# Performance work log

Hardware: AMD Instinct MI355X
Metric: run time of the kernel (lower is better)

## Reference

```python
"""One inference step (prompt group + sample group) of a hybrid decoder trunk.

Layer (pre-RMSNorm, plain residual adds):
  h = RMSNorm(x)
  [u | q | k | v | o_gate | gk_lowrank | gate_a | gate_b] = h @ w_in   (single combined input projection)
  branch A: causal multi-scale pooling mixer (4 channel groups, trailing windows 2/4/8/16,
            cumulative-sum form, mean minus token, per-group linear map, per-channel scale) -> w_pool_proj -> D_MODEL
  branch B: gated linear attention (GLA), 4 heads, low-rank forget gate, chunked exact per-token recurrence,
            per-head RMSNorm, swish output gate -> w_gla_proj -> D_MODEL
  x = x + (sigmoid(gate_a) * A + sigmoid(gate_b) * B) @ w_out
  x = x + SwiGLU(RMSNorm(x))
Final RMSNorm. 16 learned meta tokens are prepended to each prompt sequence and dropped from y_prompt.

Inputs:
  x_prompt  (BATCH, SEQ, D_MODEL)            positions 16..SEQ+15 (meta tokens at 0..15)
  x_sample  (DEC_BATCH, DEC_SEQ, D_MODEL)    positions PAST_LEN..PAST_LEN+DEC_SEQ-1
  state_pool (DEPTH, DEC_BATCH, POOL_BUF, POOL_WIDTH)  last 15 pooling-branch input rows
  state_gla  (DEPTH, DEC_BATCH, GLA_HEADS, GLA_DK, GLA_DV)  GLA recurrent matrix state
  weights (per-layer ones carry a leading DEPTH axis)
Outputs (tuple):
  y_prompt          (BATCH, SEQ, D_MODEL)
  y_sample          (DEC_BATCH, DEC_SEQ, D_MODEL)
  pool_buf_prompt   (DEPTH, BATCH, POOL_BUF, POOL_WIDTH)
  gla_state_prompt  (DEPTH, BATCH, GLA_HEADS, GLA_DK, GLA_DV)
  pool_buf_sample   (DEPTH, DEC_BATCH, POOL_BUF, POOL_WIDTH)
  gla_state_sample  (DEPTH, DEC_BATCH, GLA_HEADS, GLA_DK, GLA_DV)
"""
import math
import jax, jax.numpy as jnp
from jax import lax
import numpy as np

D_MODEL = 1024
BATCH = 8
SEQ = 2048
DEPTH = 1
DEC_BATCH = 128
DEC_SEQ = 4
PAST_LEN = 16384

N_META = 16
POOL_WIDTH = D_MODEL // 2
POOL_WINDOWS = (2, 4, 8, 16)
POOL_GROUPS = len(POOL_WINDOWS)
POOL_GROUP_DIM = POOL_WIDTH // POOL_GROUPS
POOL_BUF = max(POOL_WINDOWS) - 1
GLA_HEADS = 4
GLA_WIDTH = D_MODEL // 2
GLA_DV = GLA_WIDTH // GLA_HEADS
GLA_DK = GLA_DV // 2
GLA_KW = GLA_HEADS * GLA_DK
GLA_GATE_RANK = 16
GLA_TAU = 16.0
GLA_CHUNK = 64
D_FF = -(-8 * D_MODEL // (3 * 256)) * 256
EPS = 1e-6

_IN_SIZES = (POOL_WIDTH, GLA_KW, GLA_KW, GLA_WIDTH, GLA_WIDTH, GLA_GATE_RANK, D_MODEL, D_MODEL)
IN_DIM = sum(_IN_SIZES)
IN_SPLIT_IDX = tuple(int(s) for s in np.cumsum(_IN_SIZES)[:-1])


def _rmsnorm(x, g):
    xf = x.astype(jnp.float32)
    y = xf * lax.rsqrt(jnp.mean(xf * xf, axis=-1, keepdims=True) + EPS)
    return (y * g.astype(jnp.float32)).astype(x.dtype)


def _pool_mix(u, buf, start_pos, w_group, scale):
    T = u.shape[1]
    ext = jnp.concatenate([buf.astype(u.dtype), u], axis=1)
    c = jnp.cumsum(ext.astype(jnp.float32), axis=1)
    c = jnp.pad(c, ((0, 0), (1, 0), (0, 0)))
    pos = start_pos + jnp.arange(T)
    uf = u.astype(jnp.float32)
    outs = []
    for gi, w in enumerate(POOL_WINDOWS):
        sl = slice(gi * POOL_GROUP_DIM, (gi + 1) * POOL_GROUP_DIM)
        hi = c[:, POOL_BUF + 1:POOL_BUF + 1 + T, sl]
        lo = c[:, POOL_BUF + 1 - w:POOL_BUF + 1 - w + T, sl]
        cnt = jnp.minimum(w, pos + 1).astype(jnp.float32)[None, :, None]
        outs.append((hi - lo) / cnt - uf[:, :, sl])
    pooled = jnp.stack(outs, axis=2).astype(u.dtype)
    mixed = jnp.einsum('btgc,gcd->btgd', pooled, w_group)
    out = mixed.reshape(u.shape) * scale
    return out, ext[:, -POOL_BUF:]


def _gla_segment(q, k, v, g, S, chunk):
    B, T, H, _ = q.shape
    n = T // chunk

    def to_chunks(a):
        return a.reshape(B, n, chunk, H, a.shape[-1]).transpose(1, 0, 3, 2, 4)

    mask = jnp.tril(jnp.ones((chunk, chunk), dtype=bool))

    def step(S, inp):
        qc, kc, vc, gc = inp
        b = jnp.cumsum(gc, axis=2)
        qe = qc * jnp.exp(b)
        ke = kc * jnp.exp(-b)
        att = jnp.where(mask, jnp.einsum('bhik,bhjk->bhij', qe, ke), 0.0)
        o = jnp.einsum('bhik,bhkv->bhiv', qe, S) + jnp.einsum('bhij,bhjv->bhiv', att, vc)
        b_last = b[:, :, -1:, :]
        S = jnp.exp(b_last[:, :, 0, :])[..., None] * S + jnp.einsum(
            'bhjk,bhjv->bhkv', kc * jnp.exp(b_last - b), vc)
        return S, o

    S, o = lax.scan(step, S, (to_chunks(q), to_chunks(k), to_chunks(v), to_chunks(g)))
    o = o.transpose(1, 0, 3, 2, 4).reshape(B, T, H, v.shape[-1])
    return o, S


def _gla(q, k, v, g, S, seg_lens):
    outs = []
    start = 0
    for L in seg_lens:
        chunk = math.gcd(L, GLA_CHUNK)
        sl = slice(start, start + L)
        o, S = _gla_segment(q[:, sl], k[:, sl], v[:, sl], g[:, sl], S, chunk)
        outs.append(o)
        start += L
    return jnp.concatenate(outs, axis=1), S


def _layer(x, pool_buf, gla_S, start_pos, seg_lens, g_mix, w_in, w_gk_up, b_gk,
           w_pool_group, pool_scale, w_pool_proj, g_gla_norm, w_gla_proj, w_out,
           g_ffn, w_ffn_in, w_ffn_out):
    B, T, _ = x.shape
    h = _rmsnorm(x, g_mix)
    u, q, k, v, og, zr, ga, gb = jnp.split(h @ w_in, IN_SPLIT_IDX, axis=-1)
    pool_out, new_buf = _pool_mix(u, pool_buf, start_pos, w_pool_group, pool_scale)
    y_a = pool_out @ w_pool_proj
    f32 = jnp.float32
    qh = q.reshape(B, T, GLA_HEADS, GLA_DK).astype(f32) * (GLA_DK ** -0.5)
    kh = k.reshape(B, T, GLA_HEADS, GLA_DK).astype(f32)
    vh = v.reshape(B, T, GLA_HEADS, GLA_DV).astype(f32)
    loga = jax.nn.log_sigmoid((zr @ w_gk_up + b_gk).astype(f32)) / GLA_TAU
    loga = loga.reshape(B, T, GLA_HEADS, GLA_DK)
    o, new_S = _gla(qh, kh, vh, loga, gla_S.astype(f32), seg_lens)
    o = o * lax.rsqrt(jnp.mean(o * o, axis=-1, keepdims=True) + EPS) * g_gla_norm.astype(f32)
    o = o * jax.nn.silu(og.reshape(B, T, GLA_HEADS, GLA_DV).astype(f32))
    y_b = o.reshape(B, T, GLA_WIDTH).astype(x.dtype) @ w_gla_proj
    merged = jax.nn.sigmoid(ga) * y_a + jax.nn.sigmoid(gb) * y_b
    x = x + merged @ w_out
    h2 = _rmsnorm(x, g_ffn)
    gate, up = jnp.split(h2 @ w_ffn_in, 2, axis=-1)
    x = x + (jax.nn.silu(gate) * up) @ w_ffn_out
    return x, new_buf, new_S.astype(x.dtype)


def setup_inputs(seed: int = 0) -> dict:
    key = jax.random.key(seed)
    ks = jax.random.split(key, 20)
    f32 = jnp.float32
    nrm = lambda k, s, sc: jax.random.normal(k, s, f32) * sc
    return {
        'x_prompt': nrm(ks[0], (BATCH, SEQ, D_MODEL), 1.0),
        'x_sample': nrm(ks[1], (DEC_BATCH, DEC_SEQ, D_MODEL), 1.0),
        'state_pool': nrm(ks[2], (DEPTH, DEC_BATCH, POOL_BUF, POOL_WIDTH), 1.0),
        'state_gla': nrm(ks[3], (DEPTH, DEC_BATCH, GLA_HEADS, GLA_DK, GLA_DV), 1.0),
        'meta_tokens': nrm(ks[4], (N_META, D_MODEL), 1.0),
        'g_mix': 1.0 + nrm(ks[5], (DEPTH, D_MODEL), 0.05),
        'w_in': nrm(ks[6], (DEPTH, D_MODEL, IN_DIM), D_MODEL ** -0.5),
        'w_gk_up': nrm(ks[7], (DEPTH, GLA_GATE_RANK, GLA_KW), GLA_GATE_RANK ** -0.5),
        'b_gk': nrm(ks[8], (DEPTH, GLA_KW), 0.01),
        'w_pool_group': nrm(ks[9], (DEPTH, POOL_GROUPS, POOL_GROUP_DIM, POOL_GROUP_DIM), POOL_GROUP_DIM ** -0.5),
        'pool_scale': 1.0 + nrm(ks[10], (DEPTH, POOL_WIDTH), 0.1),
        'w_pool_proj': nrm(ks[11], (DEPTH, POOL_WIDTH, D_MODEL), POOL_WIDTH ** -0.5),
        'g_gla_norm': 1.0 + nrm(ks[12], (DEPTH, GLA_DV), 0.05),
        'w_gla_proj': nrm(ks[13], (DEPTH, GLA_WIDTH, D_MODEL), GLA_WIDTH ** -0.5),
        'w_out': nrm(ks[14], (DEPTH, D_MODEL, D_MODEL), D_MODEL ** -0.5),
        'g_ffn': 1.0 + nrm(ks[15], (DEPTH, D_MODEL), 0.05),
        'w_ffn_in': nrm(ks[16], (DEPTH, D_MODEL, 2 * D_FF), D_MODEL ** -0.5),
        'w_ffn_out': nrm(ks[17], (DEPTH, D_FF, D_MODEL), D_FF ** -0.5),
        'g_final': 1.0 + nrm(ks[18], (D_MODEL,), 0.05),
    }


def reference(x_prompt, x_sample, state_pool, state_gla, meta_tokens, g_mix, w_in, w_gk_up,
              b_gk, w_pool_group, pool_scale, w_pool_proj, g_gla_norm, w_gla_proj, w_out,
              g_ffn, w_ffn_in, w_ffn_out, g_final):
    Bp, Tp, D = x_prompt.shape
    xp = jnp.concatenate(
        [jnp.broadcast_to(meta_tokens.astype(x_prompt.dtype)[None], (Bp, N_META, D)), x_prompt], axis=1)
    xs = x_sample
    zero_buf = jnp.zeros((Bp, POOL_BUF, POOL_WIDTH), x_prompt.dtype)
    zero_S = jnp.zeros((Bp, GLA_HEADS, GLA_DK, GLA_DV), jnp.float32)
    pool_p, gla_p, pool_s, gla_s = [], [], [], []
    for l in range(DEPTH):
        params = (g_mix[l], w_in[l], w_gk_up[l], b_gk[l], w_pool_group[l], pool_scale[l],
                  w_pool_proj[l], g_gla_norm[l], w_gla_proj[l], w_out[l], g_ffn[l],
                  w_ffn_in[l], w_ffn_out[l])
        xp, bp, sp = _layer(xp, zero_buf, zero_S, 0, (N_META, Tp), *params)
        xs, bs, ss = _layer(xs, state_pool[l], state_gla[l], PAST_LEN, (xs.shape[1],), *params)
        pool_p.append(bp)
        gla_p.append(sp)
        pool_s.append(bs)
        gla_s.append(ss)
    y_prompt = _rmsnorm(xp[:, N_META:], g_final)
    y_sample = _rmsnorm(xs, g_final)
    return (y_prompt, y_sample, jnp.stack(pool_p), jnp.stack(gla_p), jnp.stack(pool_s), jnp.stack(gla_s))
```

## Files before the change

### kernel.hip

```cpp
#include <hip/hip_runtime.h>
#include <hip/hip_cooperative_groups.h>
#include <cstdio>
#include <cstdint>
namespace cg = cooperative_groups;
namespace pg8 {
#define PG8_LAS __attribute__((address_space(3)))
typedef unsigned short bf16_t;
typedef short bf16x8 __attribute__((ext_vector_type(8)));
typedef float f32x4 __attribute__((ext_vector_type(4)));
typedef unsigned u32x4 __attribute__((ext_vector_type(4)));
constexpr int BM = 256, BK = 64, HALF = 128, HTB = HALF * BK * 2  , STAGE_BYTES = 8 * HTB, NXCD = 8, WGM = 8;

__host__ __device__ __forceinline__ int lds_byte(int r, int c) { const int st = (r >> 4) * 2 + (c >> 5), rr = r & 15, cc = c & 31, ob = rr * 64 + cc * 2; return st * 1024 + (ob ^ (((ob >> 9) & 1) << 5)); }
__host__ __device__ __forceinline__ void stage_rc(int b, int& R, int& C) { const int st = b / 1024, sb = b % 1024, swz = sb ^ (((sb >> 9) & 1) << 5); R = (st >> 1) * 16 + swz / 64; C = (st & 1) * 32 + (swz % 64) / 2; }
__host__ __device__ __forceinline__ int perm32(int rho) { const int n = rho >> 4, i = rho & 15; return 8 * (i >> 2) + 4 * n + (i & 3); }

struct Unit { int pm, pn, k0; };
struct Gemm { const bf16_t* A; const bf16_t* Bt; int ld, K; };

struct StaticOrder {
    int nM, nN, nwg, G, c;
    __host__ __device__ void init(int M, int N, int G_, int c_) { nM = M / BM; nN = N / BM; nwg = nM * nN; G = G_; c = c_; }
    __host__ __device__ bool next(int i, Unit& u) const {
        const long L = (long)i * G + c; if (L >= nwg) return false;
        int wgid = (int)L; { const int q = nwg / NXCD, r = nwg % NXCD, xcd = wgid % NXCD, off = wgid / NXCD; wgid = (xcd < r ? xcd * (q + 1) : r * (q + 1) + (xcd - r) * q) + off; }
        const int nig = WGM * nN, gid = wgid / nig, fm = gid * WGM, gsz = (nM - fm) < WGM ? (nM - fm) : WGM;
        u.pm = fm + ((wgid % nig) % gsz); u.pn = (wgid % nig) / gsz; u.k0 = 0; return true;
    }
    __device__ __forceinline__ void a_ready(const Unit&) const {}
    __device__ __forceinline__ void done(const Unit&) const {}
};

__device__ __forceinline__ unsigned cvt_pk_bf16(float lo, float hi) { unsigned r; asm volatile("v_cvt_pk_bf16_f32 %0, %1, %2" : "=v"(r) : "v"(lo), "v"(hi)); return r; }
typedef float f32x2 __attribute__((ext_vector_type(2)));
__device__ __forceinline__ f32x2 gelu_pk(f32x2 v) {
    const f32x2 av = __builtin_elementwise_abs(v), d = av * 0.2316418882f + 1.0f;
    f32x2 t; t.x = __builtin_amdgcn_rcpf(d.x); t.y = __builtin_amdgcn_rcpf(d.y);
    f32x2 q = t * 0.5307027145f + (-0.7265760135f); q = q * t + 0.7107068705f; q = q * t + (-0.142248368f); q = q * t + 0.127414796f; q = q * t;
    const f32x2 s = (v * v) * (-0.72134752044f);
    f32x2 e; e.x = __builtin_amdgcn_exp2f(s.x); e.y = __builtin_amdgcn_exp2f(s.y);
    const f32x2 m = v * (q * e), r = v - m;
    f32x2 o; o.x = v.x < 0.f ? m.x : r.x; o.y = v.y < 0.f ? m.y : r.y; return o;
}

template <int ACT  > struct EpiBf16 {
    static constexpr bool PERM = true, AFTER_DRAIN = false; static_assert(ACT == 0 || ACT == 1, "EpiBf16: ACT is 0 (none) or 1 (gelu_pk)");
    bf16_t* O; int ldc; const float* bias; int split_cols; size_t split_stride; float scale0;
    __device__ __forceinline__ void operator()(const f32x4 (&acc)[2][2][4][2], const Unit& u, int wr, int wc, int fr, int fq) const {
        const int row0 = u.pm * BM + wr * 64 + fr; int colt = u.pn * BM; bf16_t* base = O;
        float sc = 1.f; if (split_cols) { const int t = colt / split_cols; base += (size_t)t * split_stride; colt -= t * split_cols; if (t == 0) sc = scale0; }
        const int col0 = colt + wc * 32 + 8 * fq, bcol0 = u.pn * BM + wc * 32 + 8 * fq;
        f32x4 bv[2][2];
#pragma unroll
        for (int bj = 0; bj < 2; ++bj)
#pragma unroll
            for (int n = 0; n < 2; ++n) bv[bj][n] = bias ? *(const f32x4*)(bias + bcol0 + bj * HALF + 4 * n) : (f32x4){0.f, 0.f, 0.f, 0.f};
#pragma unroll
        for (int ai = 0; ai < 2; ++ai)
#pragma unroll
            for (int m = 0; m < 4; ++m) { bf16_t* rowp = base + (size_t)(row0 + ai * HALF + m * 16) * ldc + col0;
#pragma unroll
                for (int bj = 0; bj < 2; ++bj) { f32x4 v0 = acc[ai][bj][m][0] + bv[bj][0], v1 = acc[ai][bj][m][1] + bv[bj][1];
                    if (ACT == 1) { f32x2 a = gelu_pk((f32x2){v0[0], v0[1]}), b = gelu_pk((f32x2){v0[2], v0[3]}), c = gelu_pk((f32x2){v1[0], v1[1]}), d = gelu_pk((f32x2){v1[2], v1[3]});
                        v0 = (f32x4){a.x, a.y, b.x, b.y}; v1 = (f32x4){c.x, c.y, d.x, d.y}; }
                    v0 = v0 * sc; v1 = v1 * sc; u32x4 w; w.x = cvt_pk_bf16(v0[0], v0[1]); w.y = cvt_pk_bf16(v0[2], v0[3]); w.z = cvt_pk_bf16(v1[0], v1[1]); w.w = cvt_pk_bf16(v1[2], v1[3]);
                    *(u32x4*)(rowp + bj * HALF) = w; } }
    }
};
constexpr int R_SAMPLE = 16384, R_META = 16896, R_END = 17024, MP = 17152, M2 = 16896, DM = 1024, NMT = MP / 256;
constexpr float RMS_EPS = 1e-6f;
typedef unsigned u32x2 __attribute__((ext_vector_type(2)));
__device__ __forceinline__ float bflo(unsigned w) { return __uint_as_float(w << 16); }
__device__ __forceinline__ float bfhi(unsigned w) { return __uint_as_float(w & 0xffff0000u); }
__device__ __forceinline__ float bf2f(bf16_t h) { return __uint_as_float((unsigned)h << 16); }
__device__ __forceinline__ float sigm(float x) { return __builtin_amdgcn_rcpf(1.f + __expf(-x)); }
struct RowMap { const float* xp; const float* xs; const float* meta; float* out; float* xscr; };
__device__ __forceinline__ const float* xrow_ptr(const RowMap& R, int r) {
    if (r < R_SAMPLE) return R.xp + (size_t)r * DM;
    if (r < R_META) return R.xs + (size_t)(r - R_SAMPLE) * DM;
    if (r < R_END) return R.meta + (size_t)((r - R_META) & 15) * DM;
    return nullptr;
}
__device__ __forceinline__ float* orow_ptr(const RowMap& R, int r) {
    if (r < M2) return R.out + (size_t)r * DM;
    return R.xscr + (size_t)(r - M2) * DM;
}

struct EpiMerge {
    static constexpr bool PERM = true, AFTER_DRAIN = false;
    const bf16_t* P; bf16_t* MG;
    __device__ __forceinline__ void operator()(const f32x4 (&acc)[2][2][4][2], const Unit& u, int wr, int wc, int fr, int fq) const {
        const int which = u.pm >= NMT ? 1 : 0; const int pm = u.pm - NMT * which, pn = u.pn - 4 * which;
        const int row0 = pm * BM + wr * 64 + fr, col0 = pn * BM + wc * 32 + 8 * fq;
        const bf16_t* gbase = P + 2048 + which * 1024;
#pragma unroll
        for (int ai = 0; ai < 2; ++ai)
#pragma unroll
            for (int m = 0; m < 4; ++m) { const size_t r = (size_t)(row0 + ai * HALF + m * 16);
#pragma unroll
                for (int bj = 0; bj < 2; ++bj) { const int c = col0 + bj * HALF;
                    const u32x4 gw = *(const u32x4*)(gbase + r * 4096 + c);
                    const f32x4 v0 = acc[ai][bj][m][0], v1 = acc[ai][bj][m][1];
                    float o0 = v0[0] * sigm(bflo(gw.x)), o1 = v0[1] * sigm(bfhi(gw.x)), o2 = v0[2] * sigm(bflo(gw.y)), o3 = v0[3] * sigm(bfhi(gw.y));
                    float o4 = v1[0] * sigm(bflo(gw.z)), o5 = v1[1] * sigm(bfhi(gw.z)), o6 = v1[2] * sigm(bflo(gw.w)), o7 = v1[3] * sigm(bfhi(gw.w));
                    bf16_t* dst = MG + r * 1024 + c;
                    if (which) { const u32x4 ow = *(const u32x4*)dst;
                        o0 += bflo(ow.x); o1 += bfhi(ow.x); o2 += bflo(ow.y); o3 += bfhi(ow.y); o4 += bflo(ow.z); o5 += bfhi(ow.z); o6 += bflo(ow.w); o7 += bfhi(ow.w); }
                    u32x4 w; w.x = cvt_pk_bf16(o0, o1); w.y = cvt_pk_bf16(o2, o3); w.z = cvt_pk_bf16(o4, o5); w.w = cvt_pk_bf16(o6, o7);
                    *(u32x4*)dst = w; } }
    }
};
struct EpiRes1 {
    static constexpr bool PERM = false, AFTER_DRAIN = false;
    RowMap R; bf16_t* X1B; float* SSP;
    __device__ __forceinline__ void operator()(const f32x4 (&acc)[2][2][4][2], const Unit& u, int wr, int wc, int fr, int fq) const {
        const int col0 = u.pn * BM + wc * 32 + 4 * fq;
#pragma unroll
        for (int ai = 0; ai < 2; ++ai)
#pragma unroll
            for (int m = 0; m < 4; ++m) { const int r = u.pm * BM + ai * HALF + wr * 64 + m * 16 + fr;
                const float* xr = xrow_ptr(R, r); float* orow = orow_ptr(R, r); float ss = 0.f;
#pragma unroll
                for (int bj = 0; bj < 2; ++bj)
#pragma unroll
                    for (int n = 0; n < 2; ++n) { const int c = col0 + bj * HALF + n * 16;
                        f32x4 v = acc[ai][bj][m][n]; if (xr) v += *(const f32x4*)(xr + c);
                        *(f32x4*)(orow + c) = v; ss += (v[0] * v[0] + v[1] * v[1]) + (v[2] * v[2] + v[3] * v[3]);
                        u32x2 w; w.x = cvt_pk_bf16(v[0], v[1]); w.y = cvt_pk_bf16(v[2], v[3]); *(u32x2*)(X1B + (size_t)r * DM + c) = w; }
                ss += __shfl_xor(ss, 16); ss += __shfl_xor(ss, 32);
                if (fq == 0) SSP[(size_t)r * 16 + u.pn * 4 + wc] = ss;
                if (m & 1) asm volatile("" ::: "memory"); }
    }
};
struct EpiSwiglu {
    static constexpr bool PERM = true, AFTER_DRAIN = false;
    const float* SSP; bf16_t* ACT; int ldact;
    __device__ __forceinline__ void operator()(const f32x4 (&acc)[2][2][4][2], const Unit& u, int wr, int wc, int fr, int fq) const {
        const int col0 = u.pn * HALF + wc * 32 + 8 * fq;
#pragma unroll
        for (int ai = 0; ai < 2; ++ai)
#pragma unroll
            for (int m = 0; m < 4; ++m) { const int r = u.pm * BM + ai * HALF + wr * 64 + m * 16 + fr;
                const f32x4* sp = (const f32x4*)(SSP + (size_t)r * 16); const f32x4 s0 = sp[0], s1 = sp[1], s2 = sp[2], s3 = sp[3];
                const float tot = (((s0[0] + s0[1]) + (s0[2] + s0[3])) + ((s1[0] + s1[1]) + (s1[2] + s1[3]))) + (((s2[0] + s2[1]) + (s2[2] + s2[3])) + ((s3[0] + s3[1]) + (s3[2] + s3[3])));
                const float rstd = rsqrtf(tot * (1.f / DM) + RMS_EPS);
                float o[8];
#pragma unroll
                for (int n = 0; n < 2; ++n)
#pragma unroll
                    for (int j = 0; j < 4; ++j) { const float g = acc[ai][0][m][n][j] * rstd, up = acc[ai][1][m][n][j] * rstd; o[n * 4 + j] = g * sigm(g) * up; }
                u32x4 w; w.x = cvt_pk_bf16(o[0], o[1]); w.y = cvt_pk_bf16(o[2], o[3]); w.z = cvt_pk_bf16(o[4], o[5]); w.w = cvt_pk_bf16(o[6], o[7]);
                *(u32x4*)(ACT + (size_t)r * ldact + col0) = w; }
    }
};
struct EpiRes2 {
    static constexpr bool PERM = false, AFTER_DRAIN = false;
    RowMap R;
    __device__ __forceinline__ void operator()(const f32x4 (&acc)[2][2][4][2], const Unit& u, int wr, int wc, int fr, int fq) const {
        const int col0 = u.pn * BM + wc * 32 + 4 * fq;
#pragma unroll
        for (int ai = 0; ai < 2; ++ai)
#pragma unroll
            for (int m = 0; m < 4; ++m) { const int r = u.pm * BM + ai * HALF + wr * 64 + m * 16 + fr;
                float* orow = orow_ptr(R, r);
#pragma unroll
                for (int bj = 0; bj < 2; ++bj)
#pragma unroll
                    for (int n = 0; n < 2; ++n) { const int c = col0 + bj * HALF + n * 16;
                        const f32x4 v = acc[ai][bj][m][n] + *(const f32x4*)(orow + c); *(f32x4*)(orow + c) = v; }
                if (m & 1) asm volatile("" ::: "memory"); }
    }
};
constexpr int NSPLIT = 11, KSPLIT = 256;
struct EpiPart {
    static constexpr bool PERM = false, AFTER_DRAIN = false;
    float* PART;
    __device__ __forceinline__ void operator()(const f32x4 (&acc)[2][2][4][2], const Unit& u, int wr, int wc, int fr, int fq) const {
        const int col0 = u.pn * BM + wc * 32 + 4 * fq; float* pb = PART + (size_t)(u.k0 / KSPLIT) * 512 * DM;
#pragma unroll
        for (int ai = 0; ai < 2; ++ai)
#pragma unroll
            for (int m = 0; m < 4; ++m) { const int r = u.pm * BM + ai * HALF + wr * 64 + m * 16 + fr - R_SAMPLE;
#pragma unroll
                for (int bj = 0; bj < 2; ++bj)
#pragma unroll
                    for (int n = 0; n < 2; ++n) *(f32x4*)(pb + (size_t)r * DM + col0 + bj * HALF + n * 16) = acc[ai][bj][m][n]; }
    }
};
struct PairOrder {
    StaticOrder base;
    __device__ void init(int G_, int c_) { base.init(M2, DM, G_, c_); }
    __device__ bool next(int i, Unit& u) const { if (!base.next(i >> 1, u)) return false; if (i & 1) { u.pm += NMT; u.pn += 4; } return true; }
    __device__ __forceinline__ void a_ready(const Unit&) const {}
    __device__ __forceinline__ void done(const Unit&) const {}
};
struct MiniOrder {
    int G, c;
    __device__ bool next(int i, Unit& u) const { const int L = i * G + c; if (L >= 8 * NSPLIT) return false; const int tile = L / NSPLIT, sp = L - tile * NSPLIT; u.pm = 64 + (tile >> 2); u.pn = tile & 3; u.k0 = sp * KSPLIT; return true; }
    __device__ __forceinline__ void a_ready(const Unit&) const {}
    __device__ __forceinline__ void done(const Unit&) const {}
};
template <class Epi, class Sched, bool ALIGN_EPI = false, bool SP2 = false>
__device__ __forceinline__ void gemm_phase(PG8_LAS unsigned char* lds, const Gemm g, const Sched& S, const Epi& E) {
    const int tid = threadIdx.x, wid = __builtin_amdgcn_readfirstlane(tid >> 6), lane = tid & 63, wr = wid >> 2, wc = wid & 3, fr = lane & 15, fq = lane >> 4;
    const int LD = g.ld, nt = g.K / BK;
    unsigned voffA[2], voffB[2];
#pragma unroll
    for (int i = 0; i < 2; ++i) { int R, C; stage_rc(tid * 16 + i * 8192, R, C); const int Rb = Epi::PERM ? ((R & ~31) + perm32(R & 31)) : R;
        voffA[i] = (unsigned)(R * LD + C) * 2u; voffB[i] = (unsigned)(Rb * LD + C) * 2u; }
    const size_t kstep = (size_t)(BK * 2);
    const size_t hstep = (size_t)HALF * LD * 2;
    const size_t tstep = 2 * hstep;
    const unsigned ldsw = (unsigned)wid * 1024u;
    const int aoff = lds_byte(wr * 64 + fr, fq * 8), boff = lds_byte(wc * 32 + fr, fq * 8);
#define PG8_SA(b, h) (((b) * 2 + (h)) * HTB)
#define PG8_SB(b, h) ((4 + (b) * 2 + (h)) * HTB)
#define PG8_STAGE(bufoff, gbase, voff) do { _Pragma("unroll") for (int _i = 0; _i < 2; ++_i) \
        __builtin_amdgcn_global_load_lds((const unsigned*)((const char*)(gbase) + (voff)[_i]), (PG8_LAS unsigned*)(lds + (bufoff) + ldsw + _i * 8192), 16, 0, 0); } while (0)
#define PG8_LDA(dst, b, h) do { _Pragma("unroll") for (int m = 0; m < 4; ++m) _Pragma("unroll") for (int k = 0; k < 2; ++k) dst[m][k] = *(const PG8_LAS bf16x8*)(lds + PG8_SA(b, h) + aoff + m * 2048 + k * 1024); } while (0)
#define PG8_LDB(dst, b, h) do { _Pragma("unroll") for (int n = 0; n < 2; ++n) _Pragma("unroll") for (int k = 0; k < 2; ++k) dst[n][k] = *(const PG8_LAS bf16x8*)(lds + PG8_SB(b, h) + boff + n * 2048 + k * 1024); } while (0)
#define PG8_MMA(ai, bj, At, Bt) do { __builtin_amdgcn_s_setprio(1); _Pragma("unroll") for (int m = 0; m < 4; ++m) _Pragma("unroll") for (int n = 0; n < 2; ++n) _Pragma("unroll") for (int k = 0; k < 2; ++k) \
        acc[ai][bj][m][n] = __builtin_amdgcn_mfma_f32_16x16x32_bf16(Bt[n][k], At[m][k], acc[ai][bj][m][n], 0, 0, 0); __builtin_amdgcn_s_setprio(0); } while (0)
#define PG8_WAIT_V(n) asm volatile("s_waitcnt vmcnt(" #n ")" ::: "memory")
#define PG8_WAIT_L(n) asm volatile("s_waitcnt lgkmcnt(" #n ")" ::: "memory")
#define PG8_BAR __builtin_amdgcn_s_barrier()
#define PG8_SCHED __builtin_amdgcn_sched_barrier(0)
    Unit cur, nxt; int ui = 0;
    if (!S.next(0, cur)) return;
    f32x4 acc[2][2][4][2];
#pragma unroll
    for (int a = 0; a < 2; ++a)
#pragma unroll
        for (int b = 0; b < 2; ++b)
#pragma unroll
            for (int m = 0; m < 4; ++m)
#pragma unroll
                for (int n = 0; n < 2; ++n) acc[a][b][m][n] = (f32x4){0.f, 0.f, 0.f, 0.f};
    bf16x8 At[4][2], B0[2][2], B1[2][2];
    const char* cA = (const char*)g.A + (size_t)cur.pm * tstep + (size_t)cur.k0 * 2; const char* cB = (const char*)g.Bt + (size_t)cur.pn * tstep + (size_t)cur.k0 * 2;
    S.a_ready(cur);
    if constexpr (SP2) {
        PG8_STAGE(PG8_SB(0, 0), cB, voffB); PG8_STAGE(PG8_SB(0, 1), cB + hstep, voffB); PG8_STAGE(PG8_SA(0, 0), cA, voffA); PG8_STAGE(PG8_SA(0, 1), cA + hstep, voffA);
        if (wr == 1) PG8_BAR;
        PG8_WAIT_V(2); PG8_BAR;
        PG8_STAGE(PG8_SB(1, 0), cB + kstep, voffB); PG8_STAGE(PG8_SA(1, 0), cA + kstep, voffA); PG8_STAGE(PG8_SB(1, 1), cB + hstep + kstep, voffB);
        PG8_WAIT_V(6); PG8_BAR;
    } else {
        PG8_STAGE(PG8_SB(0, 0), cB, voffB); PG8_STAGE(PG8_SA(0, 0), cA, voffA); PG8_STAGE(PG8_SB(0, 1), cB + hstep, voffB); PG8_STAGE(PG8_SA(0, 1), cA + hstep, voffA);
        if (wr == 1) PG8_BAR;
        PG8_WAIT_V(4); PG8_BAR;
        PG8_STAGE(PG8_SB(1, 0), cB + kstep, voffB); PG8_STAGE(PG8_SA(1, 0), cA + kstep, voffA); PG8_STAGE(PG8_SB(1, 1), cB + hstep + kstep, voffB);
        PG8_WAIT_V(6); PG8_BAR;
    }
    for (;;) {
        const bool has_next = S.next(ui + 1, nxt);
        const char* nA = has_next ? (const char*)g.A + (size_t)nxt.pm * tstep + (size_t)nxt.k0 * 2 : cA; const char* nB = has_next ? (const char*)g.Bt + (size_t)nxt.pn * tstep + (size_t)nxt.k0 * 2 : cB;
        for (int t = 0; t < nt; t += 2) {
            const bool last = (t == nt - 2);
            const char* a1 = cA + (size_t)(t + 1) * kstep;
            const char* a2 = last ? nA : cA + (size_t)(t + 2) * kstep; const char* b2 = last ? nB : cB + (size_t)(t + 2) * kstep;
            const char* a3 = a2 + kstep; const char* b3 = b2 + kstep;
            if (last && has_next) S.a_ready(nxt);
            if constexpr (SP2) {
            PG8_LDB(B0, 0, 0); PG8_LDB(B1, 0, 1); PG8_SCHED; PG8_LDA(At, 0, 0); PG8_STAGE(PG8_SA(1, 1), a1 + hstep, voffA);
            PG8_WAIT_V(8); PG8_WAIT_L(0); PG8_BAR; PG8_MMA(0, 0, At, B0); PG8_MMA(0, 1, At, B1); PG8_BAR; PG8_SCHED;
            PG8_LDA(At, 0, 1); PG8_STAGE(PG8_SB(0, 0), b2, voffB); PG8_STAGE(PG8_SB(0, 1), b2 + hstep, voffB); PG8_STAGE(PG8_SA(0, 0), a2, voffA);
            PG8_WAIT_V(8); PG8_WAIT_L(0); PG8_BAR; PG8_MMA(1, 0, At, B0); PG8_MMA(1, 1, At, B1); PG8_BAR; PG8_SCHED;
            PG8_LDB(B0, 1, 0); PG8_LDB(B1, 1, 1); PG8_SCHED; PG8_LDA(At, 1, 0); PG8_STAGE(PG8_SA(0, 1), a2 + hstep, voffA);
            PG8_WAIT_V(8); PG8_WAIT_L(0); PG8_BAR; PG8_MMA(0, 0, At, B0); PG8_MMA(0, 1, At, B1); PG8_BAR; PG8_SCHED;
            PG8_LDA(At, 1, 1); PG8_STAGE(PG8_SB(1, 0), b3, voffB); PG8_STAGE(PG8_SB(1, 1), b3 + hstep, voffB); PG8_STAGE(PG8_SA(1, 0), a3, voffA);
            PG8_WAIT_V(8); PG8_WAIT_L(0); PG8_BAR; PG8_MMA(1, 0, At, B0); PG8_MMA(1, 1, At, B1); PG8_BAR; PG8_SCHED;
            } else {
            PG8_LDB(B0, 0, 0); PG8_SCHED; PG8_LDA(At, 0, 0); PG8_STAGE(PG8_SA(1, 1), a1 + hstep, voffA);
            PG8_WAIT_L(8); PG8_BAR; PG8_WAIT_L(0); PG8_MMA(0, 0, At, B0); PG8_BAR; PG8_SCHED;
            PG8_LDB(B1, 0, 1); PG8_STAGE(PG8_SB(0, 0), b2, voffB);
            PG8_BAR; PG8_WAIT_L(0); PG8_MMA(0, 1, At, B1); PG8_BAR;
            PG8_LDA(At, 0, 1); PG8_STAGE(PG8_SA(0, 0), a2, voffA);
            PG8_BAR; PG8_WAIT_L(0); PG8_MMA(1, 0, At, B0); PG8_BAR; PG8_SCHED;
            PG8_STAGE(PG8_SB(0, 1), b2 + hstep, voffB);
            PG8_WAIT_V(6); PG8_BAR; PG8_MMA(1, 1, At, B1); PG8_BAR;
            PG8_LDB(B0, 1, 0); PG8_SCHED; PG8_LDA(At, 1, 0); PG8_STAGE(PG8_SA(0, 1), a2 + hstep, voffA);
            PG8_WAIT_L(8); PG8_BAR; PG8_WAIT_L(0); PG8_MMA(0, 0, At, B0); PG8_BAR; PG8_SCHED;
            PG8_LDB(B1, 1, 1); PG8_STAGE(PG8_SB(1, 0), b3, voffB);
            PG8_BAR; PG8_WAIT_L(0); PG8_MMA(0, 1, At, B1); PG8_BAR;
            PG8_LDA(At, 1, 1); PG8_STAGE(PG8_SA(1, 0), a3, voffA);
            PG8_BAR; PG8_WAIT_L(0); PG8_MMA(1, 0, At, B0); PG8_BAR; PG8_SCHED;
            PG8_STAGE(PG8_SB(1, 1), b3 + hstep, voffB);
            PG8_WAIT_V(6); PG8_BAR; PG8_MMA(1, 1, At, B1); PG8_BAR;
            }
        }
        if constexpr (ALIGN_EPI) { if (wr == 0) PG8_BAR; }
        if constexpr (!Epi::AFTER_DRAIN) { E(acc, cur, wr, wc, fr, fq); S.done(cur); }
        if (!has_next) break;
#pragma unroll
        for (int a = 0; a < 2; ++a)
#pragma unroll
            for (int b = 0; b < 2; ++b)
#pragma unroll
                for (int m = 0; m < 4; ++m)
#pragma unroll
                    for (int n = 0; n < 2; ++n) acc[a][b][m][n] = (f32x4){0.f, 0.f, 0.f, 0.f};
        cur = nxt; cA = nA; cB = nB; ++ui;
        if constexpr (ALIGN_EPI) { if (wr == 1) PG8_BAR; }
    }
    PG8_WAIT_V(0);
    if constexpr (!ALIGN_EPI) { if (wr == 0) PG8_BAR; }
    PG8_BAR;
    if constexpr (Epi::AFTER_DRAIN) { E.fused(acc, cur, wr, wc, fr, fq, lds, wid, lane); S.done(cur); }
#undef PG8_SA
#undef PG8_SB
#undef PG8_STAGE
#undef PG8_LDA
#undef PG8_LDB
#undef PG8_MMA
#undef PG8_WAIT_V
#undef PG8_WAIT_L
#undef PG8_BAR
#undef PG8_SCHED
}
}
#define LAS __attribute__((address_space(3)))
typedef unsigned short bf16;
typedef unsigned v4u __attribute__((ext_vector_type(4)));
typedef unsigned v2u __attribute__((ext_vector_type(2)));
typedef float f32x4 __attribute__((ext_vector_type(4)));
typedef short bf16x8 __attribute__((ext_vector_type(8)));
using pg8::R_META; using pg8::R_SAMPLE; using pg8::R_END; using pg8::MP; using pg8::M2; using pg8::DM; using pg8::NMT; using pg8::RMS_EPS;
using pg8::bf2f; using pg8::bflo; using pg8::bfhi; using pg8::sigm; using pg8::cvt_pk_bf16;
constexpr int NWAVES = 8, NTHREADS = 512;
constexpr int FF = 2816, NIN = 4096, INDIM = 4112, NBH = 32, NCH = 33, NITEM = NBH * NCH;
constexpr size_t MiB = 1u << 20;
constexpr size_t WS_CTL = 0, CTL_ZERO_BYTES = 16384;
constexpr size_t WS_WIN = 1 * MiB, WS_WCOMB = 9 * MiB, WS_WGP = 10 * MiB, WS_WOUT = 11 * MiB, WS_WFI = 13 * MiB, WS_WFO = 24 * MiB;
constexpr size_t WS_ZR = 30 * MiB;
constexpr size_t WS_XN = 32 * MiB;
constexpr size_t WS_P = 66 * MiB;
constexpr size_t WS_X1B = 160 * MiB;
constexpr size_t WS_QE = 200 * MiB, WS_KE = 209 * MiB;
constexpr size_t WS_POOLED = 218 * MiB, WS_OB = WS_POOLED + (size_t)MP * 512 * 2;
constexpr size_t WS_XS = 252 * MiB;
constexpr size_t WS_SSP1 = 253 * MiB, WS_SSP2 = 254 * MiB + MiB / 2;
constexpr size_t WS_END = 256 * MiB;
static_assert(WS_WCOMB + 1024 * 512 * 2 == WS_WGP && WS_OB + (size_t)MP * 512 * 2 <= WS_XS && WS_P + (size_t)MP * 2816 * 2 <= WS_X1B && WS_X1B + (size_t)MP * 1024 * 2 <= WS_QE, "ws map");
static_assert(WS_XN + (size_t)pg8::NSPLIT * 512 * 1024 * 4 <= WS_P, "PART");
static_assert(WS_P + (size_t)MP * 4096 * 2 <= WS_QE && WS_XN + (size_t)MP * 1024 * 2 <= WS_P && WS_SSP1 + (size_t)MP * 64 <= WS_SSP2 && WS_SSP2 + (size_t)MP * 64 <= WS_END && WS_WFO + 1024 * 2816 * 2 <= WS_ZR, "ws map 2");
constexpr size_t O_YP = 0, O_YS = 16777216, O_PBP = 17301504, O_GSP = 17362944, O_PBS = 17625088, O_GSS = 18608128, O_TOTAL = 22802432;
constexpr size_t OS_UT = 0;
constexpr size_t OS_SINT = 40 * MiB / 4;
constexpr size_t OS_DD = 60 * MiB / 4;
static_assert((size_t)NITEM * 8192 <= OS_SINT && OS_SINT + (size_t)NITEM * 8192 / 2 <= OS_DD && OS_DD + NITEM * 64 <= O_YS, "d_out scratch");
constexpr int WAVE_LDS = 18432, MISC_OFF = NWAVES * WAVE_LDS, LDS_BYTES = MISC_OFF + 256;
static_assert(LDS_BYTES >= pg8::STAGE_BYTES && LDS_BYTES >= 1024 * 80, "lds");

__device__ __forceinline__ unsigned f2bf(float f) { unsigned u = __builtin_bit_cast(unsigned, f); return (u + 0x7fffu + ((u >> 16) & 1u)) >> 16; }
__device__ __forceinline__ float wave_sum(float v) {
#pragma unroll
    for (int o = 1; o < 64; o <<= 1) v += __shfl_xor(v, o);
    return v;
}
__device__ __forceinline__ float logsig(float z) { return fminf(z, 0.f) - __logf(1.f + __expf(-fabsf(z))); }

#define XB_TMO      128
#define XB_XCNT(j)  (256  + 64 * (j))
#define XB_XSUB(j)  (1280 + 64 * (j))
#define XB_XGEN(j)  (2304 + 64 * (j))
#define XB_TOP      3328
#define XB_TOPGEN   3392
#define XCD_BAR_WORDS 3456
#define XB_SPIN_CAP (1u << 18)

__device__ __forceinline__ unsigned xb_ld(unsigned* p)              { return __hip_atomic_load(p, __ATOMIC_RELAXED, __HIP_MEMORY_SCOPE_AGENT); }
__device__ __forceinline__ unsigned xb_add(unsigned* p, unsigned v) { return __hip_atomic_fetch_add(p, v, __ATOMIC_RELAXED, __HIP_MEMORY_SCOPE_AGENT); }
__device__ __forceinline__ unsigned xb_xcc_id() { return (unsigned)__builtin_amdgcn_s_getreg((3 << 11) | 20) & 0xFu; }
#define XB_SPIN(cond, bar) do { unsigned _sp = 0; while (cond) { __builtin_amdgcn_s_sleep(1); \
    if ((++_sp & 255u) == 0u) { if (xb_ld(&(bar)[XB_TMO])) break; if (_sp > XB_SPIN_CAP) { atomicAdd(&(bar)[XB_TMO], 1u); break; } } } } while (0)

struct XcdBarrier {
    unsigned* bar; unsigned x;
    volatile LAS unsigned* st;
};

__device__ __forceinline__ XcdBarrier xcd_barrier_post(unsigned* bar, volatile LAS unsigned* st) {
    XcdBarrier b; b.bar = bar; b.x = xb_xcc_id(); b.st = st;
    if (threadIdx.x == 0) (void)xb_add(&bar[XB_XCNT(b.x)], 1u);
    return b;
}
__device__ __forceinline__ void xcd_barrier_complete(unsigned* bar, unsigned x, unsigned& nloc, unsigned& nx) {
    const unsigned G = gridDim.x * gridDim.y * gridDim.z;
    unsigned sum, cnt, mine, sp = 0u;
    for (;;) {
        sum = 0u; cnt = 0u; mine = 0u;
#pragma unroll
        for (unsigned j = 0; j < 16; ++j) { const unsigned c = xb_ld(&bar[XB_XCNT(j)]); sum += c; cnt += (c > 0u) ? 1u : 0u; mine = (j == x) ? c : mine; }
        if (sum == G) break;
        __builtin_amdgcn_s_sleep(1);
        if ((++sp & 255u) == 0u) { if (xb_ld(&bar[XB_TMO])) break; if (sp > XB_SPIN_CAP) { atomicAdd(&bar[XB_TMO], 1u); break; } }
    }
    nloc = mine > 0u ? mine : 1u; nx = cnt > 0u ? cnt : 1u;
}

__device__ __forceinline__ void xcd_barrier(const XcdBarrier& b) {
    asm volatile("s_waitcnt vmcnt(0)" ::: "memory");
    __syncthreads();
    if (threadIdx.x == 0) {
        unsigned* bar = b.bar;
        __builtin_amdgcn_s_waitcnt(0);
        unsigned nloc = b.st[0], nx = b.st[1];
        if (nloc == 0u) { xcd_barrier_complete(bar, b.x, nloc, nx); b.st[0] = nloc; b.st[1] = nx; }
        const unsigned old = xb_add(&bar[XB_XSUB(b.x)], 1u);
        const unsigned gen = old / nloc;
        if (old + 1u == (gen + 1u) * nloc) {
            __builtin_amdgcn_fence(__ATOMIC_RELEASE, "agent");
            asm volatile("s_waitcnt vmcnt(0)" ::: "memory");
            const unsigned og = xb_add(&bar[XB_TOP], 1u);
            const unsigned tg = og / nx;
            if (og + 1u == (tg + 1u) * nx) xb_add(&bar[XB_TOPGEN], 1u);
            else XB_SPIN(xb_ld(&bar[XB_TOPGEN]) == tg, bar);
            __builtin_amdgcn_fence(__ATOMIC_ACQUIRE, "agent");
            xb_add(&bar[XB_XGEN(b.x)], 1u);
            asm volatile("s_waitcnt vmcnt(0)" ::: "memory");
        } else {
            XB_SPIN(xb_ld(&bar[XB_XGEN(b.x)]) == gen, bar);
            __builtin_amdgcn_fence(__ATOMIC_ACQUIRE, "agent");
            asm volatile("s_waitcnt vmcnt(0)" ::: "memory");
        }
    }
    __syncthreads();
}

struct Args { const float* in[19]; float* out; unsigned char* ws; };

__device__ __forceinline__ void tr_item(const float* W, int ldw, bf16* WT, int K, int k0, int nsrc0, int ndst0, const float* kscale, LAS float* scr, int lane) {
    float tv[32];
#pragma unroll
    for (int i = 0; i < 32; ++i) { const int kk = 2 * i + (lane >> 5); tv[i] = W[(size_t)(k0 + kk) * ldw + nsrc0 + (lane & 31)]; }
#pragma unroll
    for (int i = 0; i < 32; ++i) { const int kk = 2 * i + (lane >> 5); float v = tv[i]; if (kscale) v *= kscale[k0 + kk]; scr[kk * 33 + (lane & 31)] = v; }
    asm volatile("s_waitcnt lgkmcnt(0)" ::: "memory");
    const int c = lane & 7;
#pragma unroll
    for (int j = 0; j < 4; ++j) { const int n = (lane >> 3) + 8 * j; const LAS float* s = scr + (8 * c) * 33 + n;
        v4u o; o.x = cvt_pk_bf16(s[0 * 33], s[1 * 33]); o.y = cvt_pk_bf16(s[2 * 33], s[3 * 33]); o.z = cvt_pk_bf16(s[4 * 33], s[5 * 33]); o.w = cvt_pk_bf16(s[6 * 33], s[7 * 33]);
        *(v4u*)(WT + (size_t)(ndst0 + n) * K + k0 + 8 * c) = o; }
    asm volatile("s_waitcnt lgkmcnt(0)" ::: "memory");
}

struct GateCol { float w[16]; float bias; };
__device__ __forceinline__ float gate_logdecay(const GateCol& gc, const float* ZR, int row) {
    const f32x4* zp = (const f32x4*)(ZR + (size_t)row * 16); const f32x4 a = zp[0], b = zp[1], c = zp[2], d = zp[3];
    float z = gc.bias;
    z += a[0] * gc.w[0]; z += a[1] * gc.w[1]; z += a[2] * gc.w[2]; z += a[3] * gc.w[3];
    z += b[0] * gc.w[4]; z += b[1] * gc.w[5]; z += b[2] * gc.w[6]; z += b[3] * gc.w[7];
    z += c[0] * gc.w[8]; z += c[1] * gc.w[9]; z += c[2] * gc.w[10]; z += c[3] * gc.w[11];
    z += d[0] * gc.w[12]; z += d[1] * gc.w[13]; z += d[2] * gc.w[14]; z += d[3] * gc.w[15];
    return logsig(z) * (1.f / 16.f);
}

template <int CTRL, int ROWMASK> __device__ __forceinline__ float dpp_add(float v) {
    const int t = __builtin_amdgcn_update_dpp(0, __builtin_bit_cast(int, v), CTRL, ROWMASK, 0xf, false);
    return v + __builtin_bit_cast(float, t);
}
__device__ __forceinline__ float scan_incl(float v) {
    v = dpp_add<0x111, 0xf>(v); v = dpp_add<0x112, 0xf>(v); v = dpp_add<0x114, 0xf>(v); v = dpp_add<0x118, 0xf>(v);
    v = dpp_add<0x142, 0xa>(v); v = dpp_add<0x143, 0xc>(v);
    return v;
}
__device__ __forceinline__ float lane_bcast(float v, int l) { return __builtin_bit_cast(float, __builtin_amdgcn_readlane(__builtin_bit_cast(int, v), l)); }
__device__ __forceinline__ void gla_a_item(int it, LAS unsigned char* wl, int lane, const bf16* P, const float* ZR, const float* w_gk_up, const float* b_gk,
                                           bf16* QE, bf16* KE, float* UT, float* DDp) {
    const int vh = it & 1, item = it >> 1, c = item % NCH, bh = item / NCH, b = bh >> 2, h = bh & 3;
    const int base = c == 0 ? R_META + b * 16 : b * 2048 + (c - 1) * 64, ntok = c == 0 ? 16 : 64;
    LAS unsigned char* kdt = wl; LAS unsigned char* vs = wl + 9216;
    const bool valid = lane < ntok; const size_t row = (size_t)(base + (valid ? lane : 0));
#pragma unroll
    for (int i = 0; i < 8; ++i) { const int rr = (lane >> 3) + 8 * i, ch = lane & 7; v4u val = (v4u){0u, 0u, 0u, 0u};
        if (rr < ntok) val = *(const v4u*)(P + (size_t)(base + rr) * NIN + 1024 + h * 128 + vh * 64 + ch * 8);
        *(LAS v4u*)(vs + rr * 144 + ch * 16) = val; }
    f32x4 zr[4];
#pragma unroll
    for (int i = 0; i < 4; ++i) zr[i] = *(const f32x4*)(ZR + row * 16 + 4 * i);
    float wreg[16];
#pragma unroll
    for (int o = 0; o < 16; ++o) wreg[o] = w_gk_up[o * 256 + h * 64 + lane];
    const float breg = b_gk[h * 64 + lane];
    const bf16* srow = P + row * NIN + (vh == 0 ? 512 : 768) + h * 64;
    const bf16* krow = P + row * NIN + 768 + h * 64;
    bf16* dst = (vh == 0 ? QE : KE) + row * 256 + h * 64;
    v4u kn = *(const v4u*)krow, sn = *(const v4u*)srow;
#pragma unroll 1
    for (int i = 0; i < 8; ++i) {
        const v4u kc = kn, scv = sn;
        if (i < 7) { kn = *(const v4u*)(krow + 8 * (i + 1)); sn = *(const v4u*)(srow + 8 * (i + 1)); }
        unsigned outw[4];
#pragma unroll
        for (int e2 = 0; e2 < 4; ++e2) { float ov[2];
#pragma unroll
            for (int t = 0; t < 2; ++t) { const int kd = 8 * i + 2 * e2 + t;
                float z = lane_bcast(breg, kd);
#pragma unroll
                for (int o = 0; o < 16; ++o) z += zr[o >> 2][o & 3] * lane_bcast(wreg[o], kd);
                const float g = valid ? logsig(z) * (1.f / 16.f) : 0.f;
                const float bc = scan_incl(g);
                const float blast = lane_bcast(bc, 63);
                const float kv = valid ? (t ? bfhi(kc[e2]) : bflo(kc[e2])) : 0.f, sv = t ? bfhi(scv[e2]) : bflo(scv[e2]);
                ov[t] = vh == 0 ? sv * 0.125f * __expf(bc) : sv * __expf(-bc);
                *(LAS unsigned short*)(kdt + kd * 144 + lane * 2) = (unsigned short)f2bf(kv * __expf(blast - bc));
                if (vh == 0 && lane == 0) DDp[item * 64 + kd] = __expf(blast); }
            outw[e2] = cvt_pk_bf16(ov[0], ov[1]); }
        if (valid) *(v4u*)(dst + 8 * i) = (v4u){outw[0], outw[1], outw[2], outw[3]};
    }
    const int n = lane & 15, quad = lane >> 4;
    bf16x8 bv[2][4];
#pragma unroll
    for (int p = 0; p < 2; ++p)
#pragma unroll
        for (int vt = 0; vt < 4; ++vt) {
#pragma unroll
            for (int e = 0; e < 8; ++e) bv[p][vt][e] = (short)*(const LAS unsigned short*)(vs + (p * 32 + quad * 8 + e) * 144 + (vt * 16 + n) * 2); }
#pragma unroll
    for (int kt = 0; kt < 4; ++kt) {
        const bf16x8 a0 = *(const LAS bf16x8*)(kdt + (kt * 16 + n) * 144 + (quad * 8) * 2), a1 = *(const LAS bf16x8*)(kdt + (kt * 16 + n) * 144 + (32 + quad * 8) * 2);
#pragma unroll
        for (int vt = 0; vt < 4; ++vt) { f32x4 acc = (f32x4){0.f, 0.f, 0.f, 0.f};
            acc = __builtin_amdgcn_mfma_f32_16x16x32_bf16(a0, bv[0][vt], acc, 0, 0, 0); acc = __builtin_amdgcn_mfma_f32_16x16x32_bf16(a1, bv[1][vt], acc, 0, 0, 0);
            const int v = vh * 64 + vt * 16 + n;
            *(f32x4*)(UT + ((size_t)item * 128 + v) * 64 + kt * 16 + quad * 4) = acc; }
    }
    asm volatile("s_waitcnt lgkmcnt(0)" ::: "memory");
}

__device__ __forceinline__ void gla_sample_item(int it, LAS unsigned char* wl, int lane, const bf16* P, const float* ZR, const float* w_gk_up, const float* b_gk,
                                                const float* state_in, float* state_out, const float* g_gla_norm, bf16* OB) {
    const int sb = it >> 2, h = it & 3, base = R_SAMPLE + sb * 4;
    LAS float* qs = (LAS float*)wl; LAS float* ks = qs + 256; LAS float* ds = ks + 256;
    GateCol gc;
#pragma unroll
    for (int r = 0; r < 16; ++r) gc.w[r] = w_gk_up[r * 256 + h * 64 + lane];
    gc.bias = b_gk[h * 64 + lane];
    float bcum[4], qv[4], kv[4]; float bc = 0.f;
#pragma unroll
    for (int j = 0; j < 4; ++j) { bc += gate_logdecay(gc, ZR, base + j); bcum[j] = bc;
        qv[j] = bf2f(P[(size_t)(base + j) * NIN + 512 + h * 64 + lane]); kv[j] = bf2f(P[(size_t)(base + j) * NIN + 768 + h * 64 + lane]); }
    float qe[4], ke[4];
#pragma unroll
    for (int j = 0; j < 4; ++j) { qe[j] = qv[j] * 0.125f * __expf(bcum[j]); ke[j] = kv[j] * __expf(-bcum[j]);
        qs[j * 64 + lane] = qe[j]; ks[j * 64 + lane] = kv[j] * __expf(bcum[3] - bcum[j]); }
    ds[lane] = __expf(bcum[3]);
    float att[4][4];
#pragma unroll
    for (int i = 0; i < 4; ++i)
#pragma unroll
        for (int j = 0; j < 4; ++j) att[i][j] = (j <= i) ? wave_sum(qe[i] * ke[j]) : 0.f;
    asm volatile("s_waitcnt lgkmcnt(0)" ::: "memory");
    float vv[4][2];
#pragma unroll
    for (int j = 0; j < 4; ++j) { vv[j][0] = bf2f(P[(size_t)(base + j) * NIN + 1024 + h * 128 + lane]); vv[j][1] = bf2f(P[(size_t)(base + j) * NIN + 1024 + h * 128 + 64 + lane]); }
    float o[4][2];
#pragma unroll
    for (int i = 0; i < 4; ++i) { o[i][0] = 0.f; o[i][1] = 0.f; }
    const float* sin_ = state_in + (size_t)it * 8192; float* sout = state_out + (size_t)it * 8192;
#pragma unroll 16
    for (int kd = 0; kd < 64; ++kd) {
        const float s0 = sin_[kd * 128 + lane], s1 = sin_[kd * 128 + 64 + lane];
        const float dk = ds[kd];
        float n0 = dk * s0, n1 = dk * s1;
#pragma unroll
        for (int i = 0; i < 4; ++i) { const float q = qs[i * 64 + kd], k = ks[i * 64 + kd]; o[i][0] += q * s0; o[i][1] += q * s1; n0 += k * vv[i][0]; n1 += k * vv[i][1]; }
        sout[kd * 128 + lane] = n0; sout[kd * 128 + 64 + lane] = n1;
    }
    const float gn0 = g_gla_norm[lane], gn1 = g_gla_norm[64 + lane];
#pragma unroll
    for (int i = 0; i < 4; ++i) {
#pragma unroll
        for (int j = 0; j < 4; ++j) if (j <= i) { o[i][0] += att[i][j] * vv[j][0]; o[i][1] += att[i][j] * vv[j][1]; }
        const float ss = wave_sum(o[i][0] * o[i][0] + o[i][1] * o[i][1]); const float rstd = rsqrtf(ss * (1.f / 128.f) + RMS_EPS);
        const float g0 = bf2f(P[(size_t)(base + i) * NIN + 1536 + h * 128 + lane]), g1 = bf2f(P[(size_t)(base + i) * NIN + 1536 + h * 128 + 64 + lane]);
        OB[(size_t)(base + i) * 512 + h * 128 + lane] = (bf16)f2bf(o[i][0] * rstd * gn0 * g0 * sigm(g0));
        OB[(size_t)(base + i) * 512 + h * 128 + 64 + lane] = (bf16)f2bf(o[i][1] * rstd * gn1 * g1 * sigm(g1));
    }
    asm volatile("s_waitcnt lgkmcnt(0)" ::: "memory");
}

__device__ __forceinline__ void ld8(const bf16* p, float (&v)[8]) { const v4u w = *(const v4u*)p; v[0] = bflo(w.x); v[1] = bfhi(w.x); v[2] = bflo(w.y); v[3] = bfhi(w.y); v[4] = bflo(w.z); v[5] = bfhi(w.z); v[6] = bflo(w.w); v[7] = bfhi(w.w); }
__device__ __forceinline__ void ld8f(const float* p, float (&v)[8]) { const f32x4 a = *(const f32x4*)p, b = *(const f32x4*)(p + 4); v[0] = a[0]; v[1] = a[1]; v[2] = a[2]; v[3] = a[3]; v[4] = b[0]; v[5] = b[1]; v[6] = b[2]; v[7] = b[3]; }
__device__ __forceinline__ void st8f(float* p, const float (&v)[8]) { *(f32x4*)p = (f32x4){v[0], v[1], v[2], v[3]}; *(f32x4*)(p + 4) = (f32x4){v[4], v[5], v[6], v[7]}; }
__device__ __forceinline__ void pool_item(int r, int lane, const bf16* P, const float* state_pool, bf16* POOLED, bf16* OB, float* out) {
    const int c0 = lane * 8, w = 2 << (lane >> 4);
    if (r >= R_END) { *(v4u*)(POOLED + (size_t)r * 512 + c0) = (v4u){0u, 0u, 0u, 0u}; *(v4u*)(OB + (size_t)r * 512 + c0) = (v4u){0u, 0u, 0u, 0u}; return; }
    float u[8], s[8]; ld8(P + (size_t)r * NIN + c0, u);
#pragma unroll
    for (int e = 0; e < 8; ++e) s[e] = u[e];
    float cnt = (float)w;
    if (r < R_SAMPLE) { const int b = r >> 11, t = r & 2047;
#pragma unroll
        for (int d = 1; d < 16; ++d) { const int tp = t - d; const int row = tp >= 0 ? r - d : R_META + b * 16 + 16 + tp; float x[8];
            if (d < w) { ld8(P + (size_t)row * NIN + c0, x);
#pragma unroll
                for (int e = 0; e < 8; ++e) s[e] += x[e]; } }
        if (t >= 2033) st8f(out + O_PBP + ((size_t)(b * 15 + (t - 2033))) * 512 + c0, u);
    } else if (r < R_META) { const int sb = (r - R_SAMPLE) >> 2, st = (r - R_SAMPLE) & 3;
#pragma unroll
        for (int d = 1; d < 16; ++d) { const int tp = st - d; float x[8];
            if (d < w) { if (tp >= 0) ld8(P + (size_t)(r - d) * NIN + c0, x); else ld8f(state_pool + ((size_t)sb * 15 + 15 + tp) * 512 + c0, x);
#pragma unroll
                for (int e = 0; e < 8; ++e) s[e] += x[e]; } }
        st8f(out + O_PBS + ((size_t)sb * 15 + 11 + st) * 512 + c0, u);
        if (st == 0) for (int k = 0; k < 11; ++k) { float x[8]; ld8f(state_pool + ((size_t)sb * 15 + 4 + k) * 512 + c0, x); st8f(out + O_PBS + ((size_t)sb * 15 + k) * 512 + c0, x); }
    } else { const int i = (r - R_META) & 15;
#pragma unroll
        for (int d = 1; d < 16; ++d) { float x[8];
            if (d < w && i - d >= 0) { ld8(P + (size_t)(r - d) * NIN + c0, x);
#pragma unroll
                for (int e = 0; e < 8; ++e) s[e] += x[e]; } }
        cnt = (float)(w < i + 1 ? w : i + 1);
    }
    const float inv = 1.f / cnt;
    v4u o; o.x = cvt_pk_bf16(s[0] * inv - u[0], s[1] * inv - u[1]); o.y = cvt_pk_bf16(s[2] * inv - u[2], s[3] * inv - u[3]);
    o.z = cvt_pk_bf16(s[4] * inv - u[4], s[5] * inv - u[5]); o.w = cvt_pk_bf16(s[6] * inv - u[6], s[7] * inv - u[7]);
    *(v4u*)(POOLED + (size_t)r * 512 + c0) = o;
}

template <int IH>
__device__ __forceinline__ void gla_c_item(int item, LAS unsigned char* wl, int lane, const bf16* P, const bf16* QE, const bf16* KE, const bf16* SINT, const float* g_gla_norm, bf16* OB) {
    const int c = item % NCH, bh = item / NCH, b = bh >> 2, h = bh & 3;
    const int base = c == 0 ? R_META + b * 16 : b * 2048 + (c - 1) * 64, ntok = c == 0 ? 16 : 64;
    const int n = lane & 15, quad = lane >> 4;
#pragma unroll
    for (int i = 0; i < 16; ++i) { const int row = (lane >> 4) + 4 * i, ch = lane & 15; v4u val = (v4u){0u, 0u, 0u, 0u};
        if (row < ntok) val = *(const v4u*)(P + (size_t)(base + row) * NIN + 1024 + h * 128 + ch * 8);
        *(LAS v4u*)(wl + row * 272 + ch * 16) = val; }
    bf16x8 qf[2][2];
#pragma unroll
    for (int li = 0; li < 2; ++li)
#pragma unroll
        for (int p = 0; p < 2; ++p) qf[li][p] = *(const bf16x8*)(QE + (size_t)(base + (2 * IH + li) * 16 + n) * 256 + h * 64 + p * 32 + quad * 8);
    constexpr int NJT = 2 * IH + 2;
    bf16x8 kf[NJT][2];
#pragma unroll
    for (int jt = 0; jt < NJT; ++jt)
#pragma unroll
        for (int p = 0; p < 2; ++p) kf[jt][p] = *(const bf16x8*)(KE + (size_t)(base + jt * 16 + n) * 256 + h * 64 + p * 32 + quad * 8);
    v4u af[2][IH + 1];
#pragma unroll
    for (int li = 0; li < 2; ++li) { const int itile = 2 * IH + li;
        f32x4 t[2 * IH + 2];
#pragma unroll
        for (int jt = 0; jt < 2 * IH + 2; ++jt) { f32x4 s = (f32x4){0.f, 0.f, 0.f, 0.f};
            if (jt <= itile) { s = __builtin_amdgcn_mfma_f32_16x16x32_bf16(kf[jt][0], qf[li][0], s, 0, 0, 0); s = __builtin_amdgcn_mfma_f32_16x16x32_bf16(kf[jt][1], qf[li][1], s, 0, 0, 0);
                if (jt == itile) {
#pragma unroll
                    for (int jj = 0; jj < 4; ++jj) if (quad * 4 + jj > n) s[jj] = 0.f; } }
            t[jt] = s; }
#pragma unroll
        for (int p = 0; p <= IH; ++p) { v4u a; a.x = cvt_pk_bf16(t[2 * p][0], t[2 * p][1]); a.y = cvt_pk_bf16(t[2 * p][2], t[2 * p][3]); a.z = cvt_pk_bf16(t[2 * p + 1][0], t[2 * p + 1][1]); a.w = cvt_pk_bf16(t[2 * p + 1][2], t[2 * p + 1][3]); af[li][p] = a; }
    }
    f32x4 acc[2][8];
#pragma unroll
    for (int li = 0; li < 2; ++li)
#pragma unroll
        for (int vt = 0; vt < 8; ++vt) acc[li][vt] = (f32x4){0.f, 0.f, 0.f, 0.f};
#pragma unroll
    for (int p = 0; p <= IH; ++p)
#pragma unroll
        for (int vt = 0; vt < 8; ++vt) { bf16x8 bvf;
#pragma unroll
            for (int e = 0; e < 8; ++e) { const int j = 32 * p + (e >> 2) * 16 + quad * 4 + (e & 3); bvf[e] = (short)*(const LAS unsigned short*)(wl + j * 272 + (vt * 16 + n) * 2); }
#pragma unroll
            for (int li = 0; li < 2; ++li) acc[li][vt] = __builtin_amdgcn_mfma_f32_16x16x32_bf16(__builtin_bit_cast(bf16x8, af[li][p]), bvf, acc[li][vt], 0, 0, 0); }
#pragma unroll
    for (int p = 0; p < 2; ++p)
#pragma unroll
        for (int vt = 0; vt < 8; ++vt) { const bf16x8 sf = *(const bf16x8*)(SINT + ((size_t)item * 128 + vt * 16 + n) * 64 + p * 32 + quad * 8);
#pragma unroll
            for (int li = 0; li < 2; ++li) acc[li][vt] = __builtin_amdgcn_mfma_f32_16x16x32_bf16(qf[li][p], sf, acc[li][vt], 0, 0, 0); }
#pragma unroll
    for (int li = 0; li < 2; ++li) { float ss[4] = {0.f, 0.f, 0.f, 0.f};
#pragma unroll
        for (int vt = 0; vt < 8; ++vt)
#pragma unroll
            for (int jj = 0; jj < 4; ++jj) ss[jj] += acc[li][vt][jj] * acc[li][vt][jj];
#pragma unroll
        for (int jj = 0; jj < 4; ++jj) { float s = ss[jj]; s += __shfl_xor(s, 1); s += __shfl_xor(s, 2); s += __shfl_xor(s, 4); s += __shfl_xor(s, 8);
            const float rstd = rsqrtf(s * (1.f / 128.f) + RMS_EPS); const int il = (2 * IH + li) * 16 + quad * 4 + jj;
            if (il < ntok) { const size_t row = (size_t)(base + il);
#pragma unroll
                for (int vt = 0; vt < 8; ++vt) { const int v = vt * 16 + n; const float og = bf2f(P[row * NIN + 1536 + h * 128 + v]);
                    OB[row * 512 + h * 128 + v] = (bf16)f2bf(acc[li][vt][jj] * rstd * g_gla_norm[v] * og * sigm(og)); } } }
    }
    asm volatile("s_waitcnt lgkmcnt(0)" ::: "memory");
}

__global__ void __launch_bounds__(NTHREADS, 2) mega_fwd(Args args) {
    extern __shared__ __attribute__((aligned(16))) unsigned char lds_raw[];
    LAS unsigned char* lds = (LAS unsigned char*)lds_raw;
    const int tid = threadIdx.x, lane = tid & 63, wave = __builtin_amdgcn_readfirstlane(tid >> 6);
    const int G = gridDim.x, gw = blockIdx.x * NWAVES + wave, NGW = G * NWAVES;
    LAS unsigned char* wl = lds + wave * WAVE_LDS;
    unsigned char* ws = args.ws; float* out = args.out;
    const float *x_prompt = args.in[0], *x_sample = args.in[1], *state_pool = args.in[2], *state_gla = args.in[3], *meta_tokens = args.in[4], *g_mix = args.in[5], *w_in = args.in[6], *w_gk_up = args.in[7], *b_gk = args.in[8],
                *w_pool_group = args.in[9], *pool_scale = args.in[10], *w_pool_proj = args.in[11], *g_gla_norm = args.in[12], *w_gla_proj = args.in[13], *w_out = args.in[14], *g_ffn = args.in[15], *w_ffn_in = args.in[16],
                *w_ffn_out = args.in[17], *g_final = args.in[18];
    bf16 *WinT = (bf16*)(ws + WS_WIN), *WcombT = (bf16*)(ws + WS_WCOMB), *WgpT = (bf16*)(ws + WS_WGP), *WoutT = (bf16*)(ws + WS_WOUT), *WfiT = (bf16*)(ws + WS_WFI), *WfoT = (bf16*)(ws + WS_WFO);
    float* ZR = (float*)(ws + WS_ZR); bf16* XN = (bf16*)(ws + WS_XN); bf16* MG = XN; bf16* P = (bf16*)(ws + WS_P); bf16* ACT = P; bf16* X1B = (bf16*)(ws + WS_X1B);
    bf16 *QE = (bf16*)(ws + WS_QE), *KE = (bf16*)(ws + WS_KE), *POOLED = (bf16*)(ws + WS_POOLED), *OB = (bf16*)(ws + WS_OB);
    float *XS = (float*)(ws + WS_XS), *SSP1 = (float*)(ws + WS_SSP1); float* PART = (float*)(ws + WS_XN);
    float* UT = out + OS_UT; bf16* SINT = (bf16*)(out + OS_SINT); float* DDp = out + OS_DD;
    const pg8::RowMap RM{x_prompt, x_sample, meta_tokens, out, XS};
    if (tid < 64) *(volatile LAS unsigned*)(lds + MISC_OFF + tid * 4) = 0u;
    __syncthreads();
    const XcdBarrier bar = xcd_barrier_post((unsigned*)(ws + WS_CTL), (volatile LAS unsigned*)(lds + MISC_OFF));
#define GRID_SYNC() xcd_barrier(bar)
#ifndef PROBE_MASK
#define PROBE_MASK 0
#endif
#define NREP(k) (((PROBE_MASK >> (k)) & 1) ? 2 : 1)

    for (int rep = 0; rep < NREP(0); ++rep) {
        LAS float* scr = (LAS float*)wl;
        constexpr int I_IN = 16 * 128, I_GP = 8 * 32, I_OUT = 16 * 32, I_FI = 16 * 176, I_FO = 44 * 32, I_ALL = I_IN + I_GP + I_OUT + I_FI + I_FO;
        for (int it = gw; it < I_ALL; it += NGW) {
            int r = it;
            if (r < I_IN) { const int kb = r / 128, n0 = (r % 128) * 32; tr_item(w_in, INDIM, WinT, 1024, kb * 64, n0 + (n0 >= 2048 ? 16 : 0), n0, nullptr, scr, lane); continue; } r -= I_IN;
            if (r < I_GP) { const int kb = r / 32, n0 = (r % 32) * 32; tr_item(w_gla_proj, 1024, WgpT, 512, kb * 64, n0, n0, nullptr, scr, lane); continue; } r -= I_GP;
            if (r < I_OUT) { const int kb = r / 32, n0 = (r % 32) * 32; tr_item(w_out, 1024, WoutT, 1024, kb * 64, n0, n0, nullptr, scr, lane); continue; } r -= I_OUT;
            if (r < I_FI) { const int kb = r / 176, n0 = (r % 176) * 32; const int pn = n0 >> 8, wi = n0 & 255; const int src = wi < 128 ? 128 * pn + wi : FF + 128 * pn + (wi - 128);
                tr_item(w_ffn_in, 2 * FF, WfiT, 1024, kb * 64, src, n0, g_ffn, scr, lane); continue; } r -= I_FI;
            { const int kb = r / 32, n0 = (r % 32) * 32; tr_item(w_ffn_out, 1024, WfoT, FF, kb * 64, n0, n0, nullptr, scr, lane); }
        }
        for (int idx = blockIdx.x * NTHREADS + tid; idx < 128 * 1024; idx += G * NTHREADS) {
            const int gq = __builtin_amdgcn_readfirstlane(idx >> 10), n = idx & 1023, g = gq >> 5;
            const float* wg = w_pool_group + (size_t)gq * 4 * 128; const float* sc = pool_scale + g * 128; const float* wp = w_pool_proj + (size_t)(g * 128) * 1024 + n;
            float a0 = 0.f, a1 = 0.f, a2 = 0.f, a3 = 0.f;
#pragma unroll 16
            for (int d = 0; d < 128; ++d) { const float t = sc[d] * wp[(size_t)d * 1024]; a0 += wg[d] * t; a1 += wg[128 + d] * t; a2 += wg[256 + d] * t; a3 += wg[384 + d] * t; }
            *(v2u*)(WcombT + (size_t)n * 512 + gq * 4) = (v2u){cvt_pk_bf16(a0, a1), cvt_pk_bf16(a2, a3)};
        }
        __syncthreads();
        for (int idx = tid; idx < 1024 * 16; idx += NTHREADS) { const int k = idx >> 4, o = idx & 15; *(LAS float*)(lds + k * 80 + o * 4) = w_in[(size_t)k * INDIM + 2048 + o]; }
        __syncthreads();
        float gm[16];
#pragma unroll
        for (int i = 0; i < 16; ++i) gm[i] = g_mix[lane + 64 * i];
        float xn[16];
        { const float* xr0 = pg8::xrow_ptr(RM, gw);
#pragma unroll
          for (int i = 0; i < 16; ++i) xn[i] = xr0 ? xr0[lane + 64 * i] : 0.f; }
        for (int r = gw; r < MP; r += NGW) {
            float x[16]; float ss = 0.f;
#pragma unroll
            for (int i = 0; i < 16; ++i) { x[i] = xn[i]; ss += x[i] * x[i]; }
            { const int rn = r + NGW; const float* xr1 = rn < MP ? pg8::xrow_ptr(RM, rn) : nullptr;
#pragma unroll
              for (int i = 0; i < 16; ++i) xn[i] = xr1 ? xr1[lane + 64 * i] : 0.f; }
            const float rstd = rsqrtf(wave_sum(ss) * (1.f / DM) + RMS_EPS);
            f32x4 z0 = (f32x4){0.f, 0.f, 0.f, 0.f}, z1 = z0, z2 = z0, z3 = z0;
#pragma unroll
            for (int i = 0; i < 16; ++i) { const float hv = x[i] * rstd * gm[i]; XN[(size_t)r * DM + lane + 64 * i] = (bf16)f2bf(hv);
                const LAS f32x4* wz = (const LAS f32x4*)(lds + (lane + 64 * i) * 80);
                z0 += hv * wz[0]; z1 += hv * wz[1]; z2 += hv * wz[2]; z3 += hv * wz[3];
                if (i & 1) __builtin_amdgcn_sched_barrier(0); }
            float zv = 0.f;
#pragma unroll
            for (int o = 0; o < 4; ++o) { const float a = wave_sum(z0[o]), b = wave_sum(z1[o]), c = wave_sum(z2[o]), d = wave_sum(z3[o]);
                zv = lane == o ? a : zv; zv = lane == 4 + o ? b : zv; zv = lane == 8 + o ? c : zv; zv = lane == 12 + o ? d : zv; }
            if (lane < 16) ZR[(size_t)r * 16 + lane] = zv;
        }
    }
    GRID_SYNC();
    for (int rep = 0; rep < NREP(1); ++rep) {
        pg8::Gemm g{XN, WinT, 1024, 1024}; pg8::StaticOrder S; S.init(MP, NIN, G, (int)blockIdx.x);
        pg8::EpiBf16<0> E{P, NIN, nullptr, 0, 0, 1.f};
        pg8::gemm_phase<pg8::EpiBf16<0>, pg8::StaticOrder, true, true>(lds, g, S, E);
    }
    GRID_SYNC();
    for (int rep = 0; rep < NREP(2); ++rep) {
        constexpr int N_A = 2 * NITEM, N_S = 512, N_ALL = N_A + N_S + MP;
        for (int it = gw; it < N_ALL; it += NGW) {
            if (it < N_A) gla_a_item(it, wl, lane, P, ZR, w_gk_up, b_gk, QE, KE, UT, DDp);
            else if (it < N_A + N_S) gla_sample_item(it - N_A, wl, lane, P, ZR, w_gk_up, b_gk, state_gla, out + O_GSS, g_gla_norm, OB);
            else pool_item(it - N_A - N_S, lane, P, state_pool, POOLED, OB, out);
        }
    }
    GRID_SYNC();
    for (int rep = 0; rep < NREP(3); ++rep)
    for (int e = blockIdx.x * NTHREADS + tid; e < NBH * 8192; e += G * NTHREADS) {
        const int bh = e >> 13, rem = e & 8191, v = rem >> 6, kd = rem & 63;
        float S = 0.f;
#pragma unroll 11
        for (int c = 0; c < NCH; ++c) { const size_t item = (size_t)bh * NCH + c;
            SINT[(item * 128 + v) * 64 + kd] = (bf16)f2bf(S);
            S = DDp[item * 64 + kd] * S + UT[(item * 128 + v) * 64 + kd]; }
        out[O_GSP + ((size_t)bh * 64 + kd) * 128 + v] = S;
    }
    GRID_SYNC();
    for (int rep = 0; rep < NREP(4); ++rep) {
        constexpr int N_C = 2 * NITEM;
        for (int it = gw; it < N_C; it += NGW) { const int item = it >> 1;
            if ((it & 1) == 0) gla_c_item<0>(item, wl, lane, P, QE, KE, SINT, g_gla_norm, OB);
            else if (item % NCH != 0) gla_c_item<1>(item, wl, lane, P, QE, KE, SINT, g_gla_norm, OB); }
    }
    GRID_SYNC();
    for (int rep = 0; rep < NREP(5); ++rep) {
        pg8::Gemm g{POOLED, WcombT, 512, 512}; pg8::PairOrder S; S.init(G, (int)blockIdx.x);
        pg8::EpiMerge E{P, MG};
        pg8::gemm_phase<pg8::EpiMerge, pg8::PairOrder, true, true>(lds, g, S, E);
    }
    GRID_SYNC();
    for (int rep = 0; rep < NREP(6); ++rep) {
        pg8::Gemm g{MG, WoutT, 1024, 1024}; pg8::StaticOrder S; S.init(M2, DM, G, (int)blockIdx.x);
        pg8::EpiRes1 E{RM, X1B, SSP1};
        pg8::gemm_phase<pg8::EpiRes1, pg8::StaticOrder, true, true>(lds, g, S, E);
    }
    GRID_SYNC();
    for (int rep = 0; rep < NREP(7); ++rep) {
        pg8::Gemm g{X1B, WfiT, 1024, 1024}; pg8::StaticOrder S; S.init(M2, 2 * FF, G, (int)blockIdx.x);
        pg8::EpiSwiglu E{SSP1, ACT, FF};
        pg8::gemm_phase<pg8::EpiSwiglu, pg8::StaticOrder, true, true>(lds, g, S, E);
    }
    GRID_SYNC();
    {
        pg8::Gemm g{ACT, WfoT, FF, FF}; pg8::StaticOrder S; S.init(R_SAMPLE, DM, G, (int)blockIdx.x);
        pg8::EpiRes2 E{RM};
        pg8::gemm_phase<pg8::EpiRes2, pg8::StaticOrder, true, true>(lds, g, S, E);
        pg8::Gemm g2{ACT, WfoT, FF, pg8::KSPLIT}; pg8::MiniOrder S2{G, (int)blockIdx.x};
        pg8::EpiPart E2{PART};
        pg8::gemm_phase<pg8::EpiPart, pg8::MiniOrder, true, true>(lds, g2, S2, E2);
    }
    GRID_SYNC();
    {
        f32x4 gf[4];
#pragma unroll
        for (int j = 0; j < 4; ++j) gf[j] = *(const f32x4*)(g_final + 4 * lane + 256 * j);
        for (int r0 = gw; r0 < M2; r0 += 2 * NGW) {
            f32x4 v[2][4];
#pragma unroll
            for (int q = 0; q < 2; ++q) { const int r = r0 + q * NGW;
                if (r < M2) {
#pragma unroll
                    for (int j = 0; j < 4; ++j) { v[q][j] = *(const f32x4*)(out + (size_t)r * DM + 4 * lane + 256 * j);
                        if (r >= R_SAMPLE) for (int sp = 0; sp < pg8::NSPLIT; ++sp) v[q][j] += *(const f32x4*)(PART + ((size_t)sp * 512 + (r - R_SAMPLE)) * DM + 4 * lane + 256 * j); } } }
#pragma unroll
            for (int q = 0; q < 2; ++q) { const int r = r0 + q * NGW;
                if (r < M2) { float ss = 0.f;
#pragma unroll
                    for (int j = 0; j < 4; ++j) ss += (v[q][j][0] * v[q][j][0] + v[q][j][1] * v[q][j][1]) + (v[q][j][2] * v[q][j][2] + v[q][j][3] * v[q][j][3]);
                    const float rstd = rsqrtf(wave_sum(ss) * (1.f / DM) + RMS_EPS);
#pragma unroll
                    for (int j = 0; j < 4; ++j) *(f32x4*)(out + (size_t)r * DM + 4 * lane + 256 * j) = v[q][j] * rstd * gf[j]; } }
        }
    }
}

extern "C" void kernel_launch(void* const* d_in, const int* in_sizes, int n_in, void* d_out, int out_size, void* d_ws, size_t ws_size, hipStream_t stream) {
    static int grid = 0;
    if (grid == 0) {
        if (n_in != 19 || (size_t)out_size != O_TOTAL || ws_size < WS_END) { fprintf(stderr, "kernel_launch: unexpected shapes (n_in %d out %d ws %zu)\n", n_in, out_size, ws_size); grid = -1; return; }
        int dev = 0, cus = 0, per_cu = 0;
        if (hipGetDevice(&dev) != hipSuccess || hipDeviceGetAttribute(&cus, hipDeviceAttributeMultiprocessorCount, dev) != hipSuccess) { grid = -1; return; }
        if (hipFuncSetAttribute((const void*)mega_fwd, hipFuncAttributeMaxDynamicSharedMemorySize, LDS_BYTES) != hipSuccess) { fprintf(stderr, "kernel_launch: hipFuncSetAttribute failed\n"); grid = -1; return; }
        if (hipOccupancyMaxActiveBlocksPerMultiprocessor(&per_cu, (const void*)mega_fwd, NTHREADS, LDS_BYTES) != hipSuccess || per_cu < 1) { fprintf(stderr, "kernel_launch: occupancy query says %d\n", per_cu); grid = -1; return; }
        grid = cus;
    }
    if (grid < 0) return;
    if (hipMemsetAsync((char*)d_ws + WS_CTL, 0, CTL_ZERO_BYTES, stream) != hipSuccess) { fprintf(stderr, "kernel_launch: memset failed\n"); return; }
    Args a{};
    for (int i = 0; i < 19; ++i) a.in[i] = (const float*)d_in[i];
    a.out = (float*)d_out; a.ws = (unsigned char*)d_ws;
    hipLaunchKernelGGL(mega_fwd, dim3(grid), dim3(NTHREADS), LDS_BYTES, stream, a);
    const hipError_t e = hipPeekAtLastError();
    if (e != hipSuccess) fprintf(stderr, "kernel_launch: launch failed: %s (grid %d)\n", hipGetErrorString(e), grid);
}
```

Measured before the change: 985.0 us.

## Fold low-rank gate projection into input GEMM and restructure GLA/pool phases

The separate per-row low-rank gate dot product (LDS-staged w_in columns) is replaced by padding the transposed input weight to 4352 columns, so the GEMM computes the 16 gate-rank outputs and a new epilogue writes them to ZR. GLA prep items now split by key half rather than value half, computing q and k scaling together and reusing exp via reciprocal. The residual epilogues prefetch all residual loads before the stores, and the pooling window branches become masked multiplies. Phase-2 work distribution is also rebalanced between GLA, sample and pool items. The risks are an extra GEMM column tile of mostly zero work and more redundant loads in pooling.

```diff
diff --git a/kernel.hip b/kernel.hip
--- a/kernel.hip
+++ b/kernel.hip
@@ -86,6 +86,29 @@
     return R.xscr + (size_t)(r - M2) * DM;
 }
 
+struct EpiIn {
+    static constexpr bool PERM = true, AFTER_DRAIN = false;
+    bf16_t* P; float* ZR;
+    __device__ __forceinline__ void operator()(const f32x4 (&acc)[2][2][4][2], const Unit& u, int wr, int wc, int fr, int fq) const {
+        const int row0 = u.pm * BM + wr * 64 + fr;
+        if (u.pn < 16) { const int col0 = u.pn * BM + wc * 32 + 8 * fq;
+#pragma unroll
+            for (int ai = 0; ai < 2; ++ai)
+#pragma unroll
+                for (int m = 0; m < 4; ++m) { bf16_t* rowp = P + (size_t)(row0 + ai * HALF + m * 16) * 4096 + col0;
+#pragma unroll
+                    for (int bj = 0; bj < 2; ++bj) { const f32x4 v0 = acc[ai][bj][m][0], v1 = acc[ai][bj][m][1];
+                        u32x4 w; w.x = cvt_pk_bf16(v0[0], v0[1]); w.y = cvt_pk_bf16(v0[2], v0[3]); w.z = cvt_pk_bf16(v1[0], v1[1]); w.w = cvt_pk_bf16(v1[2], v1[3]);
+                        *(u32x4*)(rowp + bj * HALF) = w; } }
+        } else if (wc == 0 && fq < 2) {
+#pragma unroll
+            for (int ai = 0; ai < 2; ++ai)
+#pragma unroll
+                for (int m = 0; m < 4; ++m) { float* zp = ZR + (size_t)(row0 + ai * HALF + m * 16) * 16 + 8 * fq;
+                    *(f32x4*)zp = acc[ai][0][m][0]; *(f32x4*)(zp + 4) = acc[ai][0][m][1]; }
+        }
+    }
+};
 struct EpiMerge {
     static constexpr bool PERM = true, AFTER_DRAIN = false;
     const bf16_t* P; bf16_t* MG;
@@ -116,20 +139,27 @@
     __device__ __forceinline__ void operator()(const f32x4 (&acc)[2][2][4][2], const Unit& u, int wr, int wc, int fr, int fq) const {
         const int col0 = u.pn * BM + wc * 32 + 4 * fq;
 #pragma unroll
-        for (int ai = 0; ai < 2; ++ai)
-#pragma unroll
-            for (int m = 0; m < 4; ++m) { const int r = u.pm * BM + ai * HALF + wr * 64 + m * 16 + fr;
-                const float* xr = xrow_ptr(R, r); float* orow = orow_ptr(R, r); float ss = 0.f;
+        for (int ai = 0; ai < 2; ++ai) {
+            f32x4 xv[4][2][2];
+#pragma unroll
+            for (int m = 0; m < 4; ++m) { const int r = u.pm * BM + ai * HALF + wr * 64 + m * 16 + fr; const float* xr = xrow_ptr(R, r);
 #pragma unroll
                 for (int bj = 0; bj < 2; ++bj)
 #pragma unroll
+                    for (int n = 0; n < 2; ++n) xv[m][bj][n] = xr ? *(const f32x4*)(xr + col0 + bj * HALF + n * 16) : (f32x4){0.f, 0.f, 0.f, 0.f}; }
+            asm volatile("" ::: "memory");
+#pragma unroll
+            for (int m = 0; m < 4; ++m) { const int r = u.pm * BM + ai * HALF + wr * 64 + m * 16 + fr; float* orow = orow_ptr(R, r); float ss = 0.f;
+#pragma unroll
+                for (int bj = 0; bj < 2; ++bj)
+#pragma unroll
                     for (int n = 0; n < 2; ++n) { const int c = col0 + bj * HALF + n * 16;
-                        f32x4 v = acc[ai][bj][m][n]; if (xr) v += *(const f32x4*)(xr + c);
+                        const f32x4 v = acc[ai][bj][m][n] + xv[m][bj][n];
                         *(f32x4*)(orow + c) = v; ss += (v[0] * v[0] + v[1] * v[1]) + (v[2] * v[2] + v[3] * v[3]);
                         u32x2 w; w.x = cvt_pk_bf16(v[0], v[1]); w.y = cvt_pk_bf16(v[2], v[3]); *(u32x2*)(X1B + (size_t)r * DM + c) = w; }
                 ss += __shfl_xor(ss, 16); ss += __shfl_xor(ss, 32);
-                if (fq == 0) SSP[(size_t)r * 16 + u.pn * 4 + wc] = ss;
-                if (m & 1) asm volatile("" ::: "memory"); }
+                if (fq == 0) SSP[(size_t)r * 16 + u.pn * 4 + wc] = ss; }
+            asm volatile("" ::: "memory"); }
     }
 };
 struct EpiSwiglu {
@@ -159,16 +189,22 @@
     __device__ __forceinline__ void operator()(const f32x4 (&acc)[2][2][4][2], const Unit& u, int wr, int wc, int fr, int fq) const {
         const int col0 = u.pn * BM + wc * 32 + 4 * fq;
 #pragma unroll
-        for (int ai = 0; ai < 2; ++ai)
-#pragma unroll
-            for (int m = 0; m < 4; ++m) { const int r = u.pm * BM + ai * HALF + wr * 64 + m * 16 + fr;
-                float* orow = orow_ptr(R, r);
+        for (int ai = 0; ai < 2; ++ai) {
+            f32x4 xv[4][2][2];
+#pragma unroll
+            for (int m = 0; m < 4; ++m) { const float* orow = orow_ptr(R, u.pm * BM + ai * HALF + wr * 64 + m * 16 + fr);
 #pragma unroll
                 for (int bj = 0; bj < 2; ++bj)
 #pragma unroll
-                    for (int n = 0; n < 2; ++n) { const int c = col0 + bj * HALF + n * 16;
-                        const f32x4 v = acc[ai][bj][m][n] + *(const f32x4*)(orow + c); *(f32x4*)(orow + c) = v; }
-                if (m & 1) asm volatile("" ::: "memory"); }
+                    for (int n = 0; n < 2; ++n) xv[m][bj][n] = *(const f32x4*)(orow + col0 + bj * HALF + n * 16); }
+            asm volatile("" ::: "memory");
+#pragma unroll
+            for (int m = 0; m < 4; ++m) { float* orow = orow_ptr(R, u.pm * BM + ai * HALF + wr * 64 + m * 16 + fr);
+#pragma unroll
+                for (int bj = 0; bj < 2; ++bj)
+#pragma unroll
+                    for (int n = 0; n < 2; ++n) *(f32x4*)(orow + col0 + bj * HALF + n * 16) = acc[ai][bj][m][n] + xv[m][bj][n]; }
+            asm volatile("" ::: "memory"); }
     }
 };
 constexpr int NSPLIT = 11, KSPLIT = 256;
@@ -328,10 +364,10 @@
 using pg8::R_META; using pg8::R_SAMPLE; using pg8::R_END; using pg8::MP; using pg8::M2; using pg8::DM; using pg8::NMT; using pg8::RMS_EPS;
 using pg8::bf2f; using pg8::bflo; using pg8::bfhi; using pg8::sigm; using pg8::cvt_pk_bf16;
 constexpr int NWAVES = 8, NTHREADS = 512;
-constexpr int FF = 2816, NIN = 4096, INDIM = 4112, NBH = 32, NCH = 33, NITEM = NBH * NCH;
+constexpr int FF = 2816, NINP = 4352  , NIN = 4096, INDIM = 4112, NBH = 32, NCH = 33, NITEM = NBH * NCH;
 constexpr size_t MiB = 1u << 20;
 constexpr size_t WS_CTL = 0, CTL_ZERO_BYTES = 16384;
-constexpr size_t WS_WIN = 1 * MiB, WS_WCOMB = 9 * MiB, WS_WGP = 10 * MiB, WS_WOUT = 11 * MiB, WS_WFI = 13 * MiB, WS_WFO = 24 * MiB;
+constexpr size_t WS_WIN = MiB / 2, WS_WCOMB = 9 * MiB, WS_WGP = 10 * MiB, WS_WOUT = 11 * MiB, WS_WFI = 13 * MiB, WS_WFO = 24 * MiB;
 constexpr size_t WS_ZR = 30 * MiB;
 constexpr size_t WS_XN = 32 * MiB;
 constexpr size_t WS_P = 66 * MiB;
@@ -342,6 +378,7 @@
 constexpr size_t WS_SSP1 = 253 * MiB, WS_SSP2 = 254 * MiB + MiB / 2;
 constexpr size_t WS_END = 256 * MiB;
 static_assert(WS_WCOMB + 1024 * 512 * 2 == WS_WGP && WS_OB + (size_t)MP * 512 * 2 <= WS_XS && WS_P + (size_t)MP * 2816 * 2 <= WS_X1B && WS_X1B + (size_t)MP * 1024 * 2 <= WS_QE, "ws map");
+static_assert(WS_WIN + (size_t)NINP * 1024 * 2 <= WS_WCOMB, "WinT");
 static_assert(WS_XN + (size_t)pg8::NSPLIT * 512 * 1024 * 4 <= WS_P, "PART");
 static_assert(WS_P + (size_t)MP * 4096 * 2 <= WS_QE && WS_XN + (size_t)MP * 1024 * 2 <= WS_P && WS_SSP1 + (size_t)MP * 64 <= WS_SSP2 && WS_SSP2 + (size_t)MP * 64 <= WS_END && WS_WFO + 1024 * 2816 * 2 <= WS_ZR, "ws map 2");
 constexpr size_t O_YP = 0, O_YS = 16777216, O_PBP = 17301504, O_GSP = 17362944, O_PBS = 17625088, O_GSS = 18608128, O_TOTAL = 22802432;
@@ -353,11 +390,17 @@
 static_assert(LDS_BYTES >= pg8::STAGE_BYTES && LDS_BYTES >= 1024 * 80, "lds");
 
 __device__ __forceinline__ unsigned f2bf(float f) { unsigned u = __builtin_bit_cast(unsigned, f); return (u + 0x7fffu + ((u >> 16) & 1u)) >> 16; }
-__device__ __forceinline__ float wave_sum(float v) {
-#pragma unroll
-    for (int o = 1; o < 64; o <<= 1) v += __shfl_xor(v, o);
+template <int CTRL, int ROWMASK> __device__ __forceinline__ float dpp_add(float v) {
+    const int t = __builtin_amdgcn_update_dpp(0, __builtin_bit_cast(int, v), CTRL, ROWMASK, 0xf, false);
+    return v + __builtin_bit_cast(float, t);
+}
+__device__ __forceinline__ float scan_incl(float v) {
+    v = dpp_add<0x111, 0xf>(v); v = dpp_add<0x112, 0xf>(v); v = dpp_add<0x114, 0xf>(v); v = dpp_add<0x118, 0xf>(v);
+    v = dpp_add<0x142, 0xa>(v); v = dpp_add<0x143, 0xc>(v);
     return v;
 }
+__device__ __forceinline__ float lane_bcast(float v, int l) { return __builtin_bit_cast(float, __builtin_amdgcn_readlane(__builtin_bit_cast(int, v), l)); }
+__device__ __forceinline__ float wave_sum(float v) { return lane_bcast(scan_incl(v), 63); }
 __device__ __forceinline__ float logsig(float z) { return fminf(z, 0.f) - __logf(1.f + __expf(-fabsf(z))); }
 
 #define XB_TMO      128
@@ -456,25 +499,15 @@
     return logsig(z) * (1.f / 16.f);
 }
 
-template <int CTRL, int ROWMASK> __device__ __forceinline__ float dpp_add(float v) {
-    const int t = __builtin_amdgcn_update_dpp(0, __builtin_bit_cast(int, v), CTRL, ROWMASK, 0xf, false);
-    return v + __builtin_bit_cast(float, t);
-}
-__device__ __forceinline__ float scan_incl(float v) {
-    v = dpp_add<0x111, 0xf>(v); v = dpp_add<0x112, 0xf>(v); v = dpp_add<0x114, 0xf>(v); v = dpp_add<0x118, 0xf>(v);
-    v = dpp_add<0x142, 0xa>(v); v = dpp_add<0x143, 0xc>(v);
-    return v;
-}
-__device__ __forceinline__ float lane_bcast(float v, int l) { return __builtin_bit_cast(float, __builtin_amdgcn_readlane(__builtin_bit_cast(int, v), l)); }
 __device__ __forceinline__ void gla_a_item(int it, LAS unsigned char* wl, int lane, const bf16* P, const float* ZR, const float* w_gk_up, const float* b_gk,
                                            bf16* QE, bf16* KE, float* UT, float* DDp) {
-    const int vh = it & 1, item = it >> 1, c = item % NCH, bh = item / NCH, b = bh >> 2, h = bh & 3;
+    const int kh = it & 1, item = it >> 1, c = item % NCH, bh = item / NCH, b = bh >> 2, h = bh & 3;
     const int base = c == 0 ? R_META + b * 16 : b * 2048 + (c - 1) * 64, ntok = c == 0 ? 16 : 64;
-    LAS unsigned char* kdt = wl; LAS unsigned char* vs = wl + 9216;
+    LAS unsigned char* kdt = wl; LAS unsigned char* vs = wl + 4608;
     const bool valid = lane < ntok; const size_t row = (size_t)(base + (valid ? lane : 0));
 #pragma unroll
     for (int i = 0; i < 8; ++i) { const int rr = (lane >> 3) + 8 * i, ch = lane & 7; v4u val = (v4u){0u, 0u, 0u, 0u};
-        if (rr < ntok) val = *(const v4u*)(P + (size_t)(base + rr) * NIN + 1024 + h * 128 + vh * 64 + ch * 8);
+        if (rr < ntok) val = *(const v4u*)(P + (size_t)(base + rr) * NIN + 1024 + h * 128 + ch * 8);
         *(LAS v4u*)(vs + rr * 144 + ch * 16) = val; }
     f32x4 zr[4];
 #pragma unroll
@@ -483,48 +516,56 @@
 #pragma unroll
     for (int o = 0; o < 16; ++o) wreg[o] = w_gk_up[o * 256 + h * 64 + lane];
     const float breg = b_gk[h * 64 + lane];
-    const bf16* srow = P + row * NIN + (vh == 0 ? 512 : 768) + h * 64;
-    const bf16* krow = P + row * NIN + 768 + h * 64;
-    bf16* dst = (vh == 0 ? QE : KE) + row * 256 + h * 64;
-    v4u kn = *(const v4u*)krow, sn = *(const v4u*)srow;
+    const bf16* qrow = P + row * NIN + 512 + h * 64 + 32 * kh; const bf16* krow = P + row * NIN + 768 + h * 64 + 32 * kh;
+    bf16* qdst = QE + row * 256 + h * 64 + 32 * kh; bf16* kdst = KE + row * 256 + h * 64 + 32 * kh;
+    v4u kn = *(const v4u*)krow, qn = *(const v4u*)qrow;
 #pragma unroll 1
-    for (int i = 0; i < 8; ++i) {
-        const v4u kc = kn, scv = sn;
-        if (i < 7) { kn = *(const v4u*)(krow + 8 * (i + 1)); sn = *(const v4u*)(srow + 8 * (i + 1)); }
-        unsigned outw[4];
-#pragma unroll
-        for (int e2 = 0; e2 < 4; ++e2) { float ov[2];
-#pragma unroll
-            for (int t = 0; t < 2; ++t) { const int kd = 8 * i + 2 * e2 + t;
+    for (int i = 0; i < 4; ++i) {
+        const v4u kc = kn, qc = qn;
+        if (i < 3) { kn = *(const v4u*)(krow + 8 * (i + 1)); qn = *(const v4u*)(qrow + 8 * (i + 1)); }
+        unsigned qo[4], ko[4];
+#pragma unroll
+        for (int e2 = 0; e2 < 4; ++e2) { float qev[2], kev[2];
+#pragma unroll
+            for (int t = 0; t < 2; ++t) { const int kdl = 8 * i + 2 * e2 + t, kd = 32 * kh + kdl;
                 float z = lane_bcast(breg, kd);
 #pragma unroll
                 for (int o = 0; o < 16; ++o) z += zr[o >> 2][o & 3] * lane_bcast(wreg[o], kd);
                 const float g = valid ? logsig(z) * (1.f / 16.f) : 0.f;
                 const float bc = scan_incl(g);
                 const float blast = lane_bcast(bc, 63);
-                const float kv = valid ? (t ? bfhi(kc[e2]) : bflo(kc[e2])) : 0.f, sv = t ? bfhi(scv[e2]) : bflo(scv[e2]);
-                ov[t] = vh == 0 ? sv * 0.125f * __expf(bc) : sv * __expf(-bc);
-                *(LAS unsigned short*)(kdt + kd * 144 + lane * 2) = (unsigned short)f2bf(kv * __expf(blast - bc));
-                if (vh == 0 && lane == 0) DDp[item * 64 + kd] = __expf(blast); }
-            outw[e2] = cvt_pk_bf16(ov[0], ov[1]); }
-        if (valid) *(v4u*)(dst + 8 * i) = (v4u){outw[0], outw[1], outw[2], outw[3]};
+                const float e1 = __expf(bc), e2r = __builtin_amdgcn_rcpf(e1), eb = __expf(blast);
+                const float kv = valid ? (t ? bfhi(kc[e2]) : bflo(kc[e2])) : 0.f, qv = t ? bfhi(qc[e2]) : bflo(qc[e2]);
+                qev[t] = qv * 0.125f * e1; kev[t] = kv * e2r;
+                *(LAS unsigned short*)(kdt + kdl * 144 + lane * 2) = (unsigned short)f2bf(kev[t] * eb);
+                if (lane == 0) DDp[item * 64 + kd] = eb; }
+            qo[e2] = cvt_pk_bf16(qev[0], qev[1]); ko[e2] = cvt_pk_bf16(kev[0], kev[1]); }
+        if (valid) { *(v4u*)(qdst + 8 * i) = (v4u){qo[0], qo[1], qo[2], qo[3]}; *(v4u*)(kdst + 8 * i) = (v4u){ko[0], ko[1], ko[2], ko[3]}; }
     }
     const int n = lane & 15, quad = lane >> 4;
-    bf16x8 bv[2][4];
-#pragma unroll
-    for (int p = 0; p < 2; ++p)
-#pragma unroll
-        for (int vt = 0; vt < 4; ++vt) {
-#pragma unroll
-            for (int e = 0; e < 8; ++e) bv[p][vt][e] = (short)*(const LAS unsigned short*)(vs + (p * 32 + quad * 8 + e) * 144 + (vt * 16 + n) * 2); }
-#pragma unroll
-    for (int kt = 0; kt < 4; ++kt) {
-        const bf16x8 a0 = *(const LAS bf16x8*)(kdt + (kt * 16 + n) * 144 + (quad * 8) * 2), a1 = *(const LAS bf16x8*)(kdt + (kt * 16 + n) * 144 + (32 + quad * 8) * 2);
-#pragma unroll
-        for (int vt = 0; vt < 4; ++vt) { f32x4 acc = (f32x4){0.f, 0.f, 0.f, 0.f};
-            acc = __builtin_amdgcn_mfma_f32_16x16x32_bf16(a0, bv[0][vt], acc, 0, 0, 0); acc = __builtin_amdgcn_mfma_f32_16x16x32_bf16(a1, bv[1][vt], acc, 0, 0, 0);
-            const int v = vh * 64 + vt * 16 + n;
-            *(f32x4*)(UT + ((size_t)item * 128 + v) * 64 + kt * 16 + quad * 4) = acc; }
+#pragma unroll 1
+    for (int vhf = 0; vhf < 2; ++vhf) {
+        if (vhf == 1) {
+#pragma unroll
+            for (int i = 0; i < 8; ++i) { const int rr = (lane >> 3) + 8 * i, ch = lane & 7; v4u val = (v4u){0u, 0u, 0u, 0u};
+                if (rr < ntok) val = *(const v4u*)(P + (size_t)(base + rr) * NIN + 1024 + h * 128 + 64 + ch * 8);
+                *(LAS v4u*)(vs + rr * 144 + ch * 16) = val; } }
+        bf16x8 bv[2][4];
+#pragma unroll
+        for (int p = 0; p < 2; ++p)
+#pragma unroll
+            for (int vt = 0; vt < 4; ++vt) {
+#pragma unroll
+                for (int e = 0; e < 8; ++e) bv[p][vt][e] = (short)*(const LAS unsigned short*)(vs + (p * 32 + quad * 8 + e) * 144 + (vt * 16 + n) * 2); }
+#pragma unroll
+        for (int kt = 0; kt < 2; ++kt) {
+            const bf16x8 a0 = *(const LAS bf16x8*)(kdt + (kt * 16 + n) * 144 + (quad * 8) * 2), a1 = *(const LAS bf16x8*)(kdt + (kt * 16 + n) * 144 + (32 + quad * 8) * 2);
+#pragma unroll
+            for (int vt = 0; vt < 4; ++vt) { f32x4 acc = (f32x4){0.f, 0.f, 0.f, 0.f};
+                acc = __builtin_amdgcn_mfma_f32_16x16x32_bf16(a0, bv[0][vt], acc, 0, 0, 0); acc = __builtin_amdgcn_mfma_f32_16x16x32_bf16(a1, bv[1][vt], acc, 0, 0, 0);
+                const int v = vhf * 64 + vt * 16 + n;
+                *(f32x4*)(UT + ((size_t)item * 128 + v) * 64 + 32 * kh + kt * 16 + quad * 4) = acc; }
+        }
     }
     asm volatile("s_waitcnt lgkmcnt(0)" ::: "memory");
 }
@@ -594,24 +635,25 @@
     if (r < R_SAMPLE) { const int b = r >> 11, t = r & 2047;
 #pragma unroll
         for (int d = 1; d < 16; ++d) { const int tp = t - d; const int row = tp >= 0 ? r - d : R_META + b * 16 + 16 + tp; float x[8];
-            if (d < w) { ld8(P + (size_t)row * NIN + c0, x);
-#pragma unroll
-                for (int e = 0; e < 8; ++e) s[e] += x[e]; } }
+            ld8(P + (size_t)row * NIN + c0, x); const float mk = d < w ? 1.f : 0.f;
+#pragma unroll
+            for (int e = 0; e < 8; ++e) s[e] += mk * x[e]; }
         if (t >= 2033) st8f(out + O_PBP + ((size_t)(b * 15 + (t - 2033))) * 512 + c0, u);
     } else if (r < R_META) { const int sb = (r - R_SAMPLE) >> 2, st = (r - R_SAMPLE) & 3;
 #pragma unroll
         for (int d = 1; d < 16; ++d) { const int tp = st - d; float x[8];
-            if (d < w) { if (tp >= 0) ld8(P + (size_t)(r - d) * NIN + c0, x); else ld8f(state_pool + ((size_t)sb * 15 + 15 + tp) * 512 + c0, x);
-#pragma unroll
-                for (int e = 0; e < 8; ++e) s[e] += x[e]; } }
+            if (tp >= 0) ld8(P + (size_t)(r - d) * NIN + c0, x); else ld8f(state_pool + ((size_t)sb * 15 + 15 + tp) * 512 + c0, x);
+            const float mk = d < w ? 1.f : 0.f;
+#pragma unroll
+            for (int e = 0; e < 8; ++e) s[e] += mk * x[e]; }
         st8f(out + O_PBS + ((size_t)sb * 15 + 11 + st) * 512 + c0, u);
         if (st == 0) for (int k = 0; k < 11; ++k) { float x[8]; ld8f(state_pool + ((size_t)sb * 15 + 4 + k) * 512 + c0, x); st8f(out + O_PBS + ((size_t)sb * 15 + k) * 512 + c0, x); }
     } else { const int i = (r - R_META) & 15;
 #pragma unroll
         for (int d = 1; d < 16; ++d) { float x[8];
-            if (d < w && i - d >= 0) { ld8(P + (size_t)(r - d) * NIN + c0, x);
-#pragma unroll
-                for (int e = 0; e < 8; ++e) s[e] += x[e]; } }
+            if (i - d >= 0) { ld8(P + (size_t)(r - d) * NIN + c0, x); const float mk = d < w ? 1.f : 0.f;
+#pragma unroll
+                for (int e = 0; e < 8; ++e) s[e] += mk * x[e]; } }
         cnt = (float)(w < i + 1 ? w : i + 1);
     }
     const float inv = 1.f / cnt;
@@ -717,10 +759,10 @@
 
     for (int rep = 0; rep < NREP(0); ++rep) {
         LAS float* scr = (LAS float*)wl;
-        constexpr int I_IN = 16 * 128, I_GP = 8 * 32, I_OUT = 16 * 32, I_FI = 16 * 176, I_FO = 44 * 32, I_ALL = I_IN + I_GP + I_OUT + I_FI + I_FO;
+        constexpr int I_IN = 16 * 129, I_GP = 8 * 32, I_OUT = 16 * 32, I_FI = 16 * 176, I_FO = 44 * 32, I_ALL = I_IN + I_GP + I_OUT + I_FI + I_FO;
         for (int it = gw; it < I_ALL; it += NGW) {
             int r = it;
-            if (r < I_IN) { const int kb = r / 128, n0 = (r % 128) * 32; tr_item(w_in, INDIM, WinT, 1024, kb * 64, n0 + (n0 >= 2048 ? 16 : 0), n0, nullptr, scr, lane); continue; } r -= I_IN;
+            if (r < I_IN) { const int kb = r / 129, n0 = (r % 129) * 32; tr_item(w_in, INDIM, WinT, 1024, kb * 64, n0 < 2048 ? n0 : (n0 < 4096 ? n0 + 16 : 2048), n0, nullptr, scr, lane); continue; } r -= I_IN;
             if (r < I_GP) { const int kb = r / 32, n0 = (r % 32) * 32; tr_item(w_gla_proj, 1024, WgpT, 512, kb * 64, n0, n0, nullptr, scr, lane); continue; } r -= I_GP;
             if (r < I_OUT) { const int kb = r / 32, n0 = (r % 32) * 32; tr_item(w_out, 1024, WoutT, 1024, kb * 64, n0, n0, nullptr, scr, lane); continue; } r -= I_OUT;
             if (r < I_FI) { const int kb = r / 176, n0 = (r % 176) * 32; const int pn = n0 >> 8, wi = n0 & 255; const int src = wi < 128 ? 128 * pn + wi : FF + 128 * pn + (wi - 128);
@@ -735,9 +777,7 @@
             for (int d = 0; d < 128; ++d) { const float t = sc[d] * wp[(size_t)d * 1024]; a0 += wg[d] * t; a1 += wg[128 + d] * t; a2 += wg[256 + d] * t; a3 += wg[384 + d] * t; }
             *(v2u*)(WcombT + (size_t)n * 512 + gq * 4) = (v2u){cvt_pk_bf16(a0, a1), cvt_pk_bf16(a2, a3)};
         }
-        __syncthreads();
-        for (int idx = tid; idx < 1024 * 16; idx += NTHREADS) { const int k = idx >> 4, o = idx & 15; *(LAS float*)(lds + k * 80 + o * 4) = w_in[(size_t)k * INDIM + 2048 + o]; }
-        __syncthreads();
+        for (int idx = blockIdx.x * NTHREADS + tid; idx < (NINP - 4128) * 128; idx += G * NTHREADS) ((v4u*)(WinT + (size_t)4128 * 1024))[idx] = (v4u){0u, 0u, 0u, 0u};
         float gm[16];
 #pragma unroll
         for (int i = 0; i < 16; ++i) gm[i] = g_mix[lane + 64 * i];
@@ -753,33 +793,23 @@
 #pragma unroll
               for (int i = 0; i < 16; ++i) xn[i] = xr1 ? xr1[lane + 64 * i] : 0.f; }
             const float rstd = rsqrtf(wave_sum(ss) * (1.f / DM) + RMS_EPS);
-            f32x4 z0 = (f32x4){0.f, 0.f, 0.f, 0.f}, z1 = z0, z2 = z0, z3 = z0;
-#pragma unroll
-            for (int i = 0; i < 16; ++i) { const float hv = x[i] * rstd * gm[i]; XN[(size_t)r * DM + lane + 64 * i] = (bf16)f2bf(hv);
-                const LAS f32x4* wz = (const LAS f32x4*)(lds + (lane + 64 * i) * 80);
-                z0 += hv * wz[0]; z1 += hv * wz[1]; z2 += hv * wz[2]; z3 += hv * wz[3];
-                if (i & 1) __builtin_amdgcn_sched_barrier(0); }
-            float zv = 0.f;
-#pragma unroll
-            for (int o = 0; o < 4; ++o) { const float a = wave_sum(z0[o]), b = wave_sum(z1[o]), c = wave_sum(z2[o]), d = wave_sum(z3[o]);
-                zv = lane == o ? a : zv; zv = lane == 4 + o ? b : zv; zv = lane == 8 + o ? c : zv; zv = lane == 12 + o ? d : zv; }
-            if (lane < 16) ZR[(size_t)r * 16 + lane] = zv;
+#pragma unroll
+            for (int i = 0; i < 16; ++i) XN[(size_t)r * DM + lane + 64 * i] = (bf16)f2bf(x[i] * rstd * gm[i]);
         }
     }
     GRID_SYNC();
     for (int rep = 0; rep < NREP(1); ++rep) {
-        pg8::Gemm g{XN, WinT, 1024, 1024}; pg8::StaticOrder S; S.init(MP, NIN, G, (int)blockIdx.x);
-        pg8::EpiBf16<0> E{P, NIN, nullptr, 0, 0, 1.f};
-        pg8::gemm_phase<pg8::EpiBf16<0>, pg8::StaticOrder, true, true>(lds, g, S, E);
+        pg8::Gemm g{XN, WinT, 1024, 1024}; pg8::StaticOrder S; S.init(MP, NINP, G, (int)blockIdx.x);
+        pg8::EpiIn E{P, ZR};
+        pg8::gemm_phase<pg8::EpiIn, pg8::StaticOrder, true, true>(lds, g, S, E);
     }
     GRID_SYNC();
     for (int rep = 0; rep < NREP(2); ++rep) {
         constexpr int N_A = 2 * NITEM, N_S = 512, N_ALL = N_A + N_S + MP;
-        for (int it = gw; it < N_ALL; it += NGW) {
-            if (it < N_A) gla_a_item(it, wl, lane, P, ZR, w_gk_up, b_gk, QE, KE, UT, DDp);
-            else if (it < N_A + N_S) gla_sample_item(it - N_A, wl, lane, P, ZR, w_gk_up, b_gk, state_gla, out + O_GSS, g_gla_norm, OB);
-            else pool_item(it - N_A - N_S, lane, P, state_pool, POOLED, OB, out);
-        }
+        (void)N_ALL; const int skip = NGW >= 1024 ? N_A - NGW : 0;
+        for (int it = gw; it < N_A; it += NGW) gla_a_item(it, wl, lane, P, ZR, w_gk_up, b_gk, QE, KE, UT, DDp);
+        if (gw >= skip) { for (int it = gw - skip; it < N_S; it += NGW - skip) gla_sample_item(it, wl, lane, P, ZR, w_gk_up, b_gk, state_gla, out + O_GSS, g_gla_norm, OB);
+            for (int r = gw - skip; r < MP; r += NGW - skip) pool_item(r, lane, P, state_pool, POOLED, OB, out); }
     }
     GRID_SYNC();
     for (int rep = 0; rep < NREP(3); ++rep)
```

Measured after the change: 916.2 us. 7.0% less time.
